# Performance work log

Measured on AMD Instinct MI355X. Metric: run time of the kernel, lower is better.

Reference implementation:

```python
"""One hybrid decoder layer (Hymba-style parallel head groups) over all SEQ positions.

Mixing sub-layer: adaLN-modulated pre-RMSNorm -> ONE combined input projection whose columns
are partitioned between a MoBA head group (8 heads) and an NSA head group (8 query heads, 2 KV
groups, three branches with their own K/V) -> per-head outputs concatenated -> ONE output projection
-> adaLN gate -> residual. Channel sub-layer: adaLN-modulated pre-RMSNorm -> SwiGLU FFN -> gate -> residual.
T5 relative-position bias (one table shared across layers) on all softmax logits except NSA's
compressed branch (which carries its own learned intra-block position embedding). QK-norm everywhere.

Inputs: x (BATCH, SEQ, D_MODEL), c (BATCH, D_MODEL), parameters stacked over DEPTH.
Output: (BATCH, SEQ, D_MODEL).
"""
import math
import jax, jax.numpy as jnp
from jax import lax
import numpy as np

D_MODEL = 1024
BATCH = 4
SEQ = 8192
DEPTH = 1

HEAD_DIM = 64
N_HEADS = D_MODEL // HEAD_DIM
H_A = N_HEADS // 2
H_B = N_HEADS - H_A
G_B = 2
R_B = H_B // G_B
BLK_A = 256
TOPK_A = 3
QC_A = 32
CMP_LEN = 32
CMP_STRIDE = 16
CMP_HIDDEN = 256
SEL_BLK = 64
SEL_TOPK = 16
WINDOW = 512
QC_B = 64
N_BUCKETS = 32
MAX_DIST = 128
FFN_HIDDEN = ((8 * D_MODEL // 3 + 255) // 256) * 256
ADA_CHUNKS = 6
PAD_MULT = 256
W_IN_COLS = 3 * H_A * HEAD_DIM + H_B * HEAD_DIM + 6 * G_B * HEAD_DIM + 3 * H_B
NEG = -1e30
BIG = 1e9
EPS = 1e-6


def rmsnorm(x, g):
    xf = x.astype(jnp.float32)
    y = xf * lax.rsqrt(jnp.mean(xf * xf, axis=-1, keepdims=True) + EPS)
    return (y * g.astype(jnp.float32)).astype(x.dtype)


def t5_bucket(dist):
    max_exact = N_BUCKETS // 2
    d = jnp.maximum(dist, 0)
    df = jnp.maximum(d, 1).astype(jnp.float32)
    large = max_exact + (jnp.log(df / max_exact) / math.log(MAX_DIST / max_exact)
                         * (N_BUCKETS - max_exact)).astype(jnp.int32)
    large = jnp.minimum(large, N_BUCKETS - 1)
    return jnp.where(d < max_exact, d, large)


def masked_softmax(logits, mask):
    z = jnp.where(mask, logits.astype(jnp.float32), NEG)
    p = jax.nn.softmax(z, axis=-1)
    return jnp.where(mask, p, 0.0)


def moba_attention(q, k, v, tab):
    B, H, Sp, D = q.shape
    nb = Sp // BLK_A
    n_sel = max(1, min(TOPK_A, nb - 1))
    scale = D ** -0.5
    kb = k.reshape(B, H, nb, BLK_A, D)
    vb = v.reshape(B, H, nb, BLK_A, D)
    kmean = jnp.mean(kb.astype(jnp.float32), axis=3)
    bi = jnp.arange(B)[:, None, None, None]
    hi = jnp.arange(H)[None, :, None, None]
    blk_ids = jnp.arange(nb)
    offs = jnp.arange(BLK_A)
    n_chunks = Sp // QC_A
    q_chunks = q.reshape(B, H, n_chunks, QC_A, D).transpose(2, 0, 1, 3, 4)

    def chunk(args):
        ci, qc = args
        pos_q = ci * QC_A + jnp.arange(QC_A)
        own = (ci * QC_A) // BLK_A
        s = jnp.einsum('bhqd,bhnd->bhqn', qc.astype(jnp.float32), kmean)
        s = jnp.where(blk_ids < own, s, -jnp.inf)
        top_s, top_i = lax.top_k(s, n_sel)
        sel_ok = jnp.isfinite(top_s)
        kg = kb[bi, hi, top_i]
        vg = vb[bi, hi, top_i]
        key_pos = top_i[..., None] * BLK_A + offs
        l_sel = jnp.einsum('bhqd,bhqnkd->bhqnk', qc, kg).astype(jnp.float32) * scale
        l_sel = l_sel + tab[hi[..., None], t5_bucket(pos_q[:, None, None] - key_pos)]
        l_sel = l_sel.reshape(B, H, QC_A, n_sel * BLK_A)
        m_sel = jnp.broadcast_to(sel_ok[..., None], (B, H, QC_A, n_sel, BLK_A)).reshape(B, H, QC_A, n_sel * BLK_A)
        k_own = lax.dynamic_slice_in_dim(k, own * BLK_A, BLK_A, axis=2)
        v_own = lax.dynamic_slice_in_dim(v, own * BLK_A, BLK_A, axis=2)
        own_pos = own * BLK_A + offs
        l_own = jnp.einsum('bhqd,bhkd->bhqk', qc, k_own).astype(jnp.float32) * scale
        l_own = l_own + tab[:, t5_bucket(pos_q[:, None] - own_pos[None, :])]
        m_own = jnp.broadcast_to(own_pos[None, :] <= pos_q[:, None], l_own.shape)
        p = masked_softmax(jnp.concatenate([l_sel, l_own], axis=-1),
                           jnp.concatenate([m_sel, m_own], axis=-1)).astype(v.dtype)
        p_sel, p_own = p[..., :n_sel * BLK_A], p[..., n_sel * BLK_A:]
        return (jnp.einsum('bhqk,bhqkd->bhqd', p_sel, vg.reshape(B, H, QC_A, n_sel * BLK_A, D))
                + jnp.einsum('bhqk,bhkd->bhqd', p_own, v_own))

    out = lax.map(chunk, (jnp.arange(n_chunks), q_chunks))
    return out.transpose(1, 0, 3, 2, 4).reshape(B, Sp, H * D)


def compress(kv, pe, w1, w2):
    B, G, Sp, D = kv.shape
    n_cmp = (Sp - CMP_LEN) // CMP_STRIDE + 1
    idx = jnp.arange(n_cmp)[:, None] * CMP_STRIDE + jnp.arange(CMP_LEN)[None, :]
    blocks = kv[:, :, idx] + pe
    hid = jax.nn.gelu(blocks.reshape(B, G, n_cmp, CMP_LEN * D) @ w1)
    return hid @ w2


def nsa_attention(q, k_cmp, v_cmp, k_sel, v_sel, k_win, v_win, gates, tab):
    B, G, R, Sp, D = q.shape
    scale = D ** -0.5
    n_cmp = k_cmp.shape[2]
    nb = Sp // SEL_BLK
    n_sel = min(SEL_TOPK, nb)
    cmp_end = jnp.arange(n_cmp) * CMP_STRIDE + CMP_LEN - 1
    cs = jnp.arange(n_cmp)[:, None] * CMP_STRIDE
    ss = jnp.arange(nb)[None, :] * SEL_BLK
    overlap = ((cs < ss + SEL_BLK) & (cs + CMP_LEN > ss)).astype(jnp.float32)
    ksb = k_sel.reshape(B, G, nb, SEL_BLK, D)
    vsb = v_sel.reshape(B, G, nb, SEL_BLK, D)
    k_win_p = jnp.pad(k_win, ((0, 0), (0, 0), (WINDOW, 0), (0, 0)))
    v_win_p = jnp.pad(v_win, ((0, 0), (0, 0), (WINDOW, 0), (0, 0)))
    bi = jnp.arange(B)[:, None, None, None]
    gi = jnp.arange(G)[None, :, None, None]
    hb = jnp.arange(H_B).reshape(1, G, R, 1, 1)
    blk_ids = jnp.arange(nb)
    offs = jnp.arange(SEL_BLK)
    win_offs = jnp.arange(WINDOW + QC_B)
    n_chunks = Sp // QC_B
    q_chunks = q.reshape(B, G, R, n_chunks, QC_B, D).transpose(3, 0, 1, 2, 4, 5)
    g_chunks = gates.reshape(B, G, R, n_chunks, QC_B, 3).transpose(3, 0, 1, 2, 4, 5)

    def chunk(args):
        ci, qc, gc = args
        pos_q = ci * QC_B + jnp.arange(QC_B)
        l_c = jnp.einsum('bgrqd,bgnd->bgrqn', qc, k_cmp).astype(jnp.float32) * scale
        p_c = masked_softmax(l_c, cmp_end[None, :] <= pos_q[:, None])
        o_c = jnp.einsum('bgrqn,bgnd->bgrqd', p_c.astype(v_cmp.dtype), v_cmp)
        imp = jnp.einsum('bgrqn,nj->bgqj', p_c, overlap)
        cur = pos_q // SEL_BLK
        ok = blk_ids[None, :] <= cur[:, None]
        forced = (blk_ids[None, :] == 0) | (blk_ids[None, :] == cur[:, None]) | (blk_ids[None, :] == cur[:, None] - 1)
        score = jnp.where(ok, jnp.where(forced, BIG, imp), -jnp.inf)
        top_s, top_i = lax.top_k(score, n_sel)
        sel_ok = jnp.isfinite(top_s)
        kg = ksb[bi, gi, top_i]
        vg = vsb[bi, gi, top_i]
        n_keys = n_sel * SEL_BLK
        key_pos = (top_i[..., None] * SEL_BLK + offs).reshape(B, G, QC_B, n_keys)
        l_s = jnp.einsum('bgrqd,bgqnkd->bgrqnk', qc, kg).reshape(B, G, R, QC_B, n_keys).astype(jnp.float32) * scale
        l_s = l_s + tab[hb, t5_bucket(pos_q[:, None] - key_pos)[:, :, None]]
        m_s = ((key_pos <= pos_q[:, None]) & jnp.repeat(sel_ok, SEL_BLK, axis=-1))[:, :, None]
        p_s = masked_softmax(l_s, m_s).astype(v_sel.dtype)
        o_s = jnp.einsum('bgrqk,bgqkd->bgrqd', p_s, vg.reshape(B, G, QC_B, n_keys, D))
        kw = lax.dynamic_slice_in_dim(k_win_p, ci * QC_B, WINDOW + QC_B, axis=2)
        vw = lax.dynamic_slice_in_dim(v_win_p, ci * QC_B, WINDOW + QC_B, axis=2)
        w_pos = ci * QC_B - WINDOW + win_offs
        dist = pos_q[:, None] - w_pos[None, :]
        m_w = (dist >= 0) & (dist < WINDOW) & (w_pos[None, :] >= 0)
        l_w = jnp.einsum('bgrqd,bgkd->bgrqk', qc, kw).astype(jnp.float32) * scale
        l_w = l_w + tab[:, t5_bucket(dist)].reshape(G, R, QC_B, WINDOW + QC_B)
        p_w = masked_softmax(l_w, m_w).astype(v_win.dtype)
        o_w = jnp.einsum('bgrqk,bgkd->bgrqd', p_w, vw)
        return gc[..., 0:1] * o_c + gc[..., 1:2] * o_s + gc[..., 2:3] * o_w

    out = lax.map(chunk, (jnp.arange(n_chunks), q_chunks, g_chunks))
    return out.transpose(1, 0, 4, 2, 3, 5).reshape(B, Sp, G * R * D)


def setup_inputs(seed: int = 0) -> dict:
    key = jax.random.key(seed)
    ks = jax.random.split(key, 24)
    L, D, DH = DEPTH, D_MODEL, HEAD_DIM

    def nrm(k, shape, s):
        return jax.random.normal(k, shape, jnp.float32) * s

    def gain(k, shape):
        return 1.0 + 0.05 * jax.random.normal(k, shape, jnp.float32)

    return {
        'x': nrm(ks[0], (BATCH, SEQ, D), 1.0),
        'c': nrm(ks[1], (BATCH, D), 1.0),
        'rel_bias': nrm(ks[2], (N_BUCKETS, N_HEADS), 0.5),
        'w_ada': nrm(ks[3], (L, D, ADA_CHUNKS * D), 0.5 * D ** -0.5),
        'b_ada': nrm(ks[4], (L, ADA_CHUNKS * D), 0.01),
        'g_mix': gain(ks[5], (L, D)),
        'w_in': nrm(ks[6], (L, D, W_IN_COLS), D ** -0.5),
        'q_norm_a': gain(ks[7], (L, DH)),
        'k_norm_a': gain(ks[8], (L, DH)),
        'q_norm_b': gain(ks[9], (L, DH)),
        'k_norm_cmp': gain(ks[10], (L, DH)),
        'k_norm_sel': gain(ks[11], (L, DH)),
        'k_norm_win': gain(ks[12], (L, DH)),
        'cmp_pe_k': nrm(ks[13], (L, CMP_LEN, DH), 0.5),
        'cmp_w1_k': nrm(ks[14], (L, CMP_LEN * DH, CMP_HIDDEN), (CMP_LEN * DH) ** -0.5),
        'cmp_w2_k': nrm(ks[15], (L, CMP_HIDDEN, DH), CMP_HIDDEN ** -0.5),
        'cmp_pe_v': nrm(ks[16], (L, CMP_LEN, DH), 0.5),
        'cmp_w1_v': nrm(ks[17], (L, CMP_LEN * DH, CMP_HIDDEN), (CMP_LEN * DH) ** -0.5),
        'cmp_w2_v': nrm(ks[18], (L, CMP_HIDDEN, DH), CMP_HIDDEN ** -0.5),
        'w_out': nrm(ks[19], (L, D, D), D ** -0.5),
        'g_ffn': gain(ks[20], (L, D)),
        'w_gu': nrm(ks[21], (L, D, 2 * FFN_HIDDEN), D ** -0.5),
        'w_down': nrm(ks[22], (L, FFN_HIDDEN, D), FFN_HIDDEN ** -0.5),
    }


def reference(x, c, rel_bias, w_ada, b_ada, g_mix, w_in, q_norm_a, k_norm_a, q_norm_b,
              k_norm_cmp, k_norm_sel, k_norm_win, cmp_pe_k, cmp_w1_k, cmp_w2_k,
              cmp_pe_v, cmp_w1_v, cmp_w2_v, w_out, g_ffn, w_gu, w_down):
    B, S, D = x.shape
    DH = HEAD_DIM
    Sp = -(-S // PAD_MULT) * PAD_MULT
    tab = rel_bias.T
    tab_a, tab_b = tab[:H_A], tab[H_A:]
    sizes = [H_A * DH] * 3 + [H_B * DH] + [G_B * DH] * 6 + [3 * H_B]
    split_at = [int(v) for v in np.cumsum(sizes)[:-1]]

    def heads_a(t):
        return t.reshape(B, Sp, H_A, DH).transpose(0, 2, 1, 3)

    def kv_heads(t):
        return t.reshape(B, Sp, G_B, DH).transpose(0, 2, 1, 3)

    for l in range(DEPTH):
        mod = jax.nn.silu(c) @ w_ada[l] + b_ada[l]
        sh_m, sc_m, gt_m, sh_f, sc_f, gt_f = jnp.split(mod, ADA_CHUNKS, axis=-1)
        h = rmsnorm(x, g_mix[l]) * (1.0 + sc_m[:, None]) + sh_m[:, None]
        h = jnp.pad(h, ((0, 0), (0, Sp - S), (0, 0)))
        proj = h @ w_in[l]
        qa, ka, va, qb, kc, vc, ksl, vsl, kwn, vwn, gl = jnp.split(proj, split_at, axis=-1)
        qa = rmsnorm(heads_a(qa), q_norm_a[l])
        ka = rmsnorm(heads_a(ka), k_norm_a[l])
        o_a = moba_attention(qa, ka, heads_a(va), tab_a)
        qb = rmsnorm(qb.reshape(B, Sp, G_B, R_B, DH).transpose(0, 2, 3, 1, 4), q_norm_b[l])
        k_cmp = rmsnorm(compress(kv_heads(kc), cmp_pe_k[l], cmp_w1_k[l], cmp_w2_k[l]), k_norm_cmp[l])
        v_cmp = compress(kv_heads(vc), cmp_pe_v[l], cmp_w1_v[l], cmp_w2_v[l])
        k_s = rmsnorm(kv_heads(ksl), k_norm_sel[l])
        k_w = rmsnorm(kv_heads(kwn), k_norm_win[l])
        gates = jax.nn.sigmoid(gl.reshape(B, Sp, G_B, R_B, 3).transpose(0, 2, 3, 1, 4))
        o_b = nsa_attention(qb, k_cmp, v_cmp, k_s, kv_heads(vsl), k_w, kv_heads(vwn), gates, tab_b)
        mix = jnp.concatenate([o_a, o_b], axis=-1)[:, :S]
        x = x + gt_m[:, None] * (mix @ w_out[l])
        h = rmsnorm(x, g_ffn[l]) * (1.0 + sc_f[:, None]) + sh_f[:, None]
        gate, up = jnp.split(h @ w_gu[l], 2, axis=-1)
        x = x + gt_f[:, None] * ((jax.nn.silu(gate) * up) @ w_down[l])
    return x
```

## Files before the change

kernel.hip:

```cpp
#include <hip/hip_runtime.h>
#include <hip/hip_cooperative_groups.h>
#include <cstdint>
#include <cstdio>
namespace cg = cooperative_groups;
#define HYBRID 0
namespace pg8 {
#define PG8_LAS __attribute__((address_space(3)))
typedef unsigned short bf16_t;
typedef short bf16x8 __attribute__((ext_vector_type(8)));
typedef float f32x4 __attribute__((ext_vector_type(4)));
typedef unsigned u32x4 __attribute__((ext_vector_type(4)));
constexpr int BM = 256, BK = 64, HALF = 128, HTB = HALF * BK * 2  , STAGE_BYTES = 8 * HTB, NXCD = 8, WGM = 8;

__host__ __device__ __forceinline__ int lds_byte(int r, int c) { const int st = (r >> 4) * 2 + (c >> 5), rr = r & 15, cc = c & 31, ob = rr * 64 + cc * 2; return st * 1024 + (ob ^ (((ob >> 9) & 1) << 5)); }
__host__ __device__ __forceinline__ void stage_rc(int b, int& R, int& C) { const int st = b / 1024, sb = b % 1024, swz = sb ^ (((sb >> 9) & 1) << 5); R = (st >> 1) * 16 + swz / 64; C = (st & 1) * 32 + (swz % 64) / 2; }
__host__ __device__ __forceinline__ int perm32(int rho) { const int n = rho >> 4, i = rho & 15; return 8 * (i >> 2) + 4 * n + (i & 3); }

struct Unit { int pm, pn; };
struct Gemm { const bf16_t* A; const bf16_t* Bt; int M, N, K; };

struct StaticOrder {
    int nM, nN, nwg, G, c;
    __host__ __device__ void init(int M, int N, int G_, int c_) { nM = M / BM; nN = N / BM; nwg = nM * nN; G = G_; c = c_; }
    __host__ __device__ bool next(int i, Unit& u) const {
        const long L = (long)i * G + c; if (L >= nwg) return false;
        int wgid = (int)L; { const int q = nwg / NXCD, r = nwg % NXCD, xcd = wgid % NXCD, off = wgid / NXCD; wgid = (xcd < r ? xcd * (q + 1) : r * (q + 1) + (xcd - r) * q) + off; }
        const int nig = WGM * nN, gid = wgid / nig, fm = gid * WGM, gsz = (nM - fm) < WGM ? (nM - fm) : WGM;
        u.pm = fm + ((wgid % nig) % gsz); u.pn = (wgid % nig) / gsz; return true;
    }
    __device__ __forceinline__ void a_ready(const Unit&) const {}
    __device__ __forceinline__ void done(const Unit&) const {}
};

__device__ __forceinline__ unsigned cvt_pk_bf16(float lo, float hi) { unsigned r; asm volatile("v_cvt_pk_bf16_f32 %0, %1, %2" : "=v"(r) : "v"(lo), "v"(hi)); return r; }
typedef float f32x2 __attribute__((ext_vector_type(2)));
template <class Epi, class Sched, bool ALIGN_EPI = false, bool SP2 = false>
__device__ __forceinline__ void gemm_phase(PG8_LAS unsigned char* lds, const Gemm g, const Sched& S, const Epi& E) {
    const int tid = threadIdx.x, wid = __builtin_amdgcn_readfirstlane(tid >> 6), lane = tid & 63, wr = wid >> 2, wc = wid & 3, fr = lane & 15, fq = lane >> 4;
    const int K = g.K, nt = K / BK;
    unsigned voffA[2], voffB[2];
#pragma unroll
    for (int i = 0; i < 2; ++i) { int R, C; stage_rc(tid * 16 + i * 8192, R, C); const int Rb = Epi::PERM ? ((R & ~31) + perm32(R & 31)) : R;
        voffA[i] = (unsigned)(R * K + C) * 2u; voffB[i] = (unsigned)(Rb * K + C) * 2u; }
    const size_t kstep = (size_t)(BK * 2);
    const size_t hstep = (size_t)HALF * K * 2;
    const size_t tstep = 2 * hstep;
    const unsigned ldsw = (unsigned)wid * 1024u;
    const int aoff = lds_byte(wr * 64 + fr, fq * 8), boff = lds_byte(wc * 32 + fr, fq * 8);
#define PG8_SA(b, h) (((b) * 2 + (h)) * HTB)
#define PG8_SB(b, h) ((4 + (b) * 2 + (h)) * HTB)
#define PG8_STAGE(bufoff, gbase, voff) do { _Pragma("unroll") for (int _i = 0; _i < 2; ++_i) \
        __builtin_amdgcn_global_load_lds((const unsigned*)((const char*)(gbase) + (voff)[_i]), (PG8_LAS unsigned*)(lds + (bufoff) + ldsw + _i * 8192), 16, 0, 0); } while (0)
#define PG8_LDA(dst, b, h) do { _Pragma("unroll") for (int m = 0; m < 4; ++m) _Pragma("unroll") for (int k = 0; k < 2; ++k) dst[m][k] = *(const PG8_LAS bf16x8*)(lds + PG8_SA(b, h) + aoff + m * 2048 + k * 1024); } while (0)
#define PG8_LDB(dst, b, h) do { _Pragma("unroll") for (int n = 0; n < 2; ++n) _Pragma("unroll") for (int k = 0; k < 2; ++k) dst[n][k] = *(const PG8_LAS bf16x8*)(lds + PG8_SB(b, h) + boff + n * 2048 + k * 1024); } while (0)
#define PG8_MMA(ai, bj, At, Bt) do { __builtin_amdgcn_s_setprio(1); _Pragma("unroll") for (int m = 0; m < 4; ++m) _Pragma("unroll") for (int n = 0; n < 2; ++n) _Pragma("unroll") for (int k = 0; k < 2; ++k) \
        acc[ai][bj][m][n] = __builtin_amdgcn_mfma_f32_16x16x32_bf16(Bt[n][k], At[m][k], acc[ai][bj][m][n], 0, 0, 0); __builtin_amdgcn_s_setprio(0); } while (0)
#define PG8_WAIT_V(n) asm volatile("s_waitcnt vmcnt(" #n ")" ::: "memory")
#define PG8_WAIT_L(n) asm volatile("s_waitcnt lgkmcnt(" #n ")" ::: "memory")
#define PG8_BAR __builtin_amdgcn_s_barrier()
#define PG8_SCHED __builtin_amdgcn_sched_barrier(0)
    Unit cur, nxt; int ui = 0;
    if (!S.next(0, cur)) return;
    f32x4 acc[2][2][4][2];
#pragma unroll
    for (int a = 0; a < 2; ++a)
#pragma unroll
        for (int b = 0; b < 2; ++b)
#pragma unroll
            for (int m = 0; m < 4; ++m)
#pragma unroll
                for (int n = 0; n < 2; ++n) acc[a][b][m][n] = (f32x4){0.f, 0.f, 0.f, 0.f};
    bf16x8 At[4][2], B0[2][2], B1[2][2];
    const char* cA = (const char*)g.A + (size_t)cur.pm * tstep; const char* cB = (const char*)g.Bt + (size_t)cur.pn * tstep;
    S.a_ready(cur);
    if constexpr (SP2) {
        PG8_STAGE(PG8_SB(0, 0), cB, voffB); PG8_STAGE(PG8_SB(0, 1), cB + hstep, voffB); PG8_STAGE(PG8_SA(0, 0), cA, voffA); PG8_STAGE(PG8_SA(0, 1), cA + hstep, voffA);
        if (wr == 1) PG8_BAR;
        PG8_WAIT_V(2); PG8_BAR;
        PG8_STAGE(PG8_SB(1, 0), cB + kstep, voffB); PG8_STAGE(PG8_SA(1, 0), cA + kstep, voffA); PG8_STAGE(PG8_SB(1, 1), cB + hstep + kstep, voffB);
        PG8_WAIT_V(6); PG8_BAR;
    } else {
        PG8_STAGE(PG8_SB(0, 0), cB, voffB); PG8_STAGE(PG8_SA(0, 0), cA, voffA); PG8_STAGE(PG8_SB(0, 1), cB + hstep, voffB); PG8_STAGE(PG8_SA(0, 1), cA + hstep, voffA);
        if (wr == 1) PG8_BAR;
        PG8_WAIT_V(4); PG8_BAR;
        PG8_STAGE(PG8_SB(1, 0), cB + kstep, voffB); PG8_STAGE(PG8_SA(1, 0), cA + kstep, voffA); PG8_STAGE(PG8_SB(1, 1), cB + hstep + kstep, voffB);
        PG8_WAIT_V(6); PG8_BAR;
    }
    for (;;) {
        const bool has_next = S.next(ui + 1, nxt);
        const char* nA = has_next ? (const char*)g.A + (size_t)nxt.pm * tstep : cA; const char* nB = has_next ? (const char*)g.Bt + (size_t)nxt.pn * tstep : cB;
        for (int t = 0; t < nt; t += 2) {
            const bool last = (t == nt - 2);
            const char* a1 = cA + (size_t)(t + 1) * kstep;
            const char* a2 = last ? nA : cA + (size_t)(t + 2) * kstep; const char* b2 = last ? nB : cB + (size_t)(t + 2) * kstep;
            const char* a3 = a2 + kstep; const char* b3 = b2 + kstep;
            if (last && has_next) S.a_ready(nxt);
            if constexpr (SP2) {
            PG8_LDB(B0, 0, 0); PG8_LDB(B1, 0, 1); PG8_SCHED; PG8_LDA(At, 0, 0); PG8_STAGE(PG8_SA(1, 1), a1 + hstep, voffA);
            PG8_WAIT_V(8); PG8_WAIT_L(0); PG8_BAR; PG8_MMA(0, 0, At, B0); PG8_MMA(0, 1, At, B1); PG8_BAR; PG8_SCHED;
            PG8_LDA(At, 0, 1); PG8_STAGE(PG8_SB(0, 0), b2, voffB); PG8_STAGE(PG8_SB(0, 1), b2 + hstep, voffB); PG8_STAGE(PG8_SA(0, 0), a2, voffA);
            PG8_WAIT_V(8); PG8_WAIT_L(0); PG8_BAR; PG8_MMA(1, 0, At, B0); PG8_MMA(1, 1, At, B1); PG8_BAR; PG8_SCHED;
            PG8_LDB(B0, 1, 0); PG8_LDB(B1, 1, 1); PG8_SCHED; PG8_LDA(At, 1, 0); PG8_STAGE(PG8_SA(0, 1), a2 + hstep, voffA);
            PG8_WAIT_V(8); PG8_WAIT_L(0); PG8_BAR; PG8_MMA(0, 0, At, B0); PG8_MMA(0, 1, At, B1); PG8_BAR; PG8_SCHED;
            PG8_LDA(At, 1, 1); PG8_STAGE(PG8_SB(1, 0), b3, voffB); PG8_STAGE(PG8_SB(1, 1), b3 + hstep, voffB); PG8_STAGE(PG8_SA(1, 0), a3, voffA);
            PG8_WAIT_V(8); PG8_WAIT_L(0); PG8_BAR; PG8_MMA(1, 0, At, B0); PG8_MMA(1, 1, At, B1); PG8_BAR; PG8_SCHED;
            } else {
            PG8_LDB(B0, 0, 0); PG8_SCHED; PG8_LDA(At, 0, 0); PG8_STAGE(PG8_SA(1, 1), a1 + hstep, voffA);
            PG8_WAIT_L(8); PG8_BAR; PG8_WAIT_L(0); PG8_MMA(0, 0, At, B0); PG8_BAR; PG8_SCHED;
            PG8_LDB(B1, 0, 1); PG8_STAGE(PG8_SB(0, 0), b2, voffB);
            PG8_BAR; PG8_WAIT_L(0); PG8_MMA(0, 1, At, B1); PG8_BAR;
            PG8_LDA(At, 0, 1); PG8_STAGE(PG8_SA(0, 0), a2, voffA);
            PG8_BAR; PG8_WAIT_L(0); PG8_MMA(1, 0, At, B0); PG8_BAR; PG8_SCHED;
            PG8_STAGE(PG8_SB(0, 1), b2 + hstep, voffB);
            PG8_WAIT_V(6); PG8_BAR; PG8_MMA(1, 1, At, B1); PG8_BAR;
            PG8_LDB(B0, 1, 0); PG8_SCHED; PG8_LDA(At, 1, 0); PG8_STAGE(PG8_SA(0, 1), a2 + hstep, voffA);
            PG8_WAIT_L(8); PG8_BAR; PG8_WAIT_L(0); PG8_MMA(0, 0, At, B0); PG8_BAR; PG8_SCHED;
            PG8_LDB(B1, 1, 1); PG8_STAGE(PG8_SB(1, 0), b3, voffB);
            PG8_BAR; PG8_WAIT_L(0); PG8_MMA(0, 1, At, B1); PG8_BAR;
            PG8_LDA(At, 1, 1); PG8_STAGE(PG8_SA(1, 0), a3, voffA);
            PG8_BAR; PG8_WAIT_L(0); PG8_MMA(1, 0, At, B0); PG8_BAR; PG8_SCHED;
            PG8_STAGE(PG8_SB(1, 1), b3 + hstep, voffB);
            PG8_WAIT_V(6); PG8_BAR; PG8_MMA(1, 1, At, B1); PG8_BAR;
            }
        }
        if constexpr (ALIGN_EPI) { if (wr == 0) PG8_BAR; }
        if constexpr (!Epi::AFTER_DRAIN) { E(acc, cur, wr, wc, fr, fq); S.done(cur); }
        if (!has_next) break;
#pragma unroll
        for (int a = 0; a < 2; ++a)
#pragma unroll
            for (int b = 0; b < 2; ++b)
#pragma unroll
                for (int m = 0; m < 4; ++m)
#pragma unroll
                    for (int n = 0; n < 2; ++n) acc[a][b][m][n] = (f32x4){0.f, 0.f, 0.f, 0.f};
        cur = nxt; cA = nA; cB = nB; ++ui;
        if constexpr (ALIGN_EPI) { if (wr == 1) PG8_BAR; }
    }
    PG8_WAIT_V(0);
    if constexpr (!ALIGN_EPI) { if (wr == 0) PG8_BAR; }
    PG8_BAR;
    if constexpr (Epi::AFTER_DRAIN) { E.fused(acc, cur, wr, wc, fr, fq, lds, wid, lane); S.done(cur); }
#undef PG8_SA
#undef PG8_SB
#undef PG8_STAGE
#undef PG8_LDA
#undef PG8_LDB
#undef PG8_MMA
#undef PG8_WAIT_V
#undef PG8_WAIT_L
#undef PG8_BAR
#undef PG8_SCHED
}
}
namespace pg8 {
typedef unsigned u32x2v __attribute__((ext_vector_type(2)));
constexpr int TOK_S = 8192;
constexpr float QK_EPS = 1e-6f;
constexpr float C2 = 0.125f * 1.4426950408889634f;
__device__ __forceinline__ float sigmoid_fast(float v) { return 1.f / (1.f + __expf(-v)); }
__device__ __forceinline__ float silu_fast(float v) { return v / (1.f + __expf(-v)); }

struct EpiInProj {
    static constexpr bool PERM = true, AFTER_DRAIN = false;
    bf16_t* qkv;
    float* gates;
    float* kmean_part;
    const float *qna, *kna, *qnb, *knsel, *knwin;
    __device__ __forceinline__ void operator()(const f32x4 (&acc)[2][2][4][2], const Unit& u, int wr, int wc, int fr, int fq) const {
        const int slot = u.pn * 4 + wc;
        if (slot > 44) return;
        const int b = u.pm >> 5, blk = u.pm & 31, pos0 = blk * 256 + wr * 64 + fr;
        if (slot == 44) {
            if (fq < 3) {
#pragma unroll
                for (int ai = 0; ai < 2; ++ai)
#pragma unroll
                    for (int m = 0; m < 4; ++m) { const size_t tok = (size_t)b * TOK_S + pos0 + ai * HALF + m * 16; float* gp = gates + tok * 24 + 8 * fq;
                        const f32x4 v0 = acc[ai][0][m][0], v1 = acc[ai][0][m][1];
                        *(f32x4*)gp = (f32x4){sigmoid_fast(v0[0]), sigmoid_fast(v0[1]), sigmoid_fast(v0[2]), sigmoid_fast(v0[3])};
                        *(f32x4*)(gp + 4) = (f32x4){sigmoid_fast(v1[0]), sigmoid_fast(v1[1]), sigmoid_fast(v1[2]), sigmoid_fast(v1[3])}; }
            }
            return;
        }
        const float* gain = nullptr; float qscale = 1.f; bool is_ka = false; bf16_t* dst;
        constexpr size_t BIG = (size_t)4 * 8 * TOK_S * 64, SMALL = (size_t)4 * 2 * TOK_S * 64;
        if (slot < 32) { const int kind = slot >> 3, head = slot & 7; dst = qkv + kind * BIG + ((size_t)(b * 8 + head) * TOK_S) * 64;
            if (kind == 0) { gain = qna; qscale = C2; } else if (kind == 1) { gain = kna; is_ka = true; } else if (kind == 3) { gain = qnb; qscale = C2; } }
        else { const int kind = (slot - 32) >> 1, g = slot & 1; dst = qkv + 4 * BIG + kind * SMALL + ((size_t)(b * 2 + g) * TOK_S) * 64;
            if (kind == 2) gain = knsel; else if (kind == 4) gain = knwin; }
        float gv[16];
#pragma unroll
        for (int i = 0; i < 16; ++i) gv[i] = gain ? gain[(i >> 3) * 32 + 8 * fq + (i & 7)] * qscale : 1.f;
        float cs[16];
#pragma unroll
        for (int i = 0; i < 16; ++i) cs[i] = 0.f;
#pragma unroll
        for (int ai = 0; ai < 2; ++ai)
#pragma unroll
            for (int m = 0; m < 4; ++m) {
                float v[16];
#pragma unroll
                for (int bj = 0; bj < 2; ++bj)
#pragma unroll
                    for (int n = 0; n < 2; ++n)
#pragma unroll
                        for (int j = 0; j < 4; ++j) v[bj * 8 + n * 4 + j] = acc[ai][bj][m][n][j];
                if (gain) { float ss = 0.f;
#pragma unroll
                    for (int i = 0; i < 16; ++i) ss += v[i] * v[i];
                    ss += __shfl_xor(ss, 16); ss += __shfl_xor(ss, 32);
                    const float rs = rsqrtf(ss * (1.f / 64.f) + QK_EPS);
#pragma unroll
                    for (int i = 0; i < 16; ++i) v[i] *= rs * gv[i]; }
                if (is_ka) {
#pragma unroll
                    for (int i = 0; i < 16; ++i) cs[i] += v[i]; }
                bf16_t* rp = dst + (size_t)(pos0 + ai * HALF + m * 16) * 64 + 8 * fq;
                u32x4 w0, w1;
                w0.x = cvt_pk_bf16(v[0], v[1]); w0.y = cvt_pk_bf16(v[2], v[3]); w0.z = cvt_pk_bf16(v[4], v[5]); w0.w = cvt_pk_bf16(v[6], v[7]);
                w1.x = cvt_pk_bf16(v[8], v[9]); w1.y = cvt_pk_bf16(v[10], v[11]); w1.z = cvt_pk_bf16(v[12], v[13]); w1.w = cvt_pk_bf16(v[14], v[15]);
                *(u32x4*)rp = w0; *(u32x4*)(rp + 32) = w1;
            }
        if (is_ka) {
#pragma unroll
            for (int i = 0; i < 16; ++i) { float s = cs[i]; s += __shfl_xor(s, 1); s += __shfl_xor(s, 2); s += __shfl_xor(s, 4); s += __shfl_xor(s, 8); cs[i] = s; }
            if (fr == 0) { float* kp = kmean_part + ((size_t)((b * 8 + (slot & 7)) * 32 + blk) * 2 + wr) * 64 + 8 * fq;
                *(f32x4*)kp = (f32x4){cs[0], cs[1], cs[2], cs[3]}; *(f32x4*)(kp + 4) = (f32x4){cs[4], cs[5], cs[6], cs[7]};
                *(f32x4*)(kp + 32) = (f32x4){cs[8], cs[9], cs[10], cs[11]}; *(f32x4*)(kp + 36) = (f32x4){cs[12], cs[13], cs[14], cs[15]}; }
        }
    }
};
struct EpiOutProj {
    static constexpr bool PERM = false, AFTER_DRAIN = false;
    const float* x; float* out; const float* gt;
    __device__ __forceinline__ void operator()(const f32x4 (&acc)[2][2][4][2], const Unit& u, int wr, int wc, int fr, int fq) const {
        const int b = u.pm >> 5; const int col0 = u.pn * BM + wc * 32 + 4 * fq; const float* gtb = gt + (size_t)b * 6144;
#pragma unroll
        for (int bj = 0; bj < 2; ++bj)
#pragma unroll
            for (int n = 0; n < 2; ++n) { const int c = col0 + bj * HALF + n * 16; const f32x4 g4 = *(const f32x4*)(gtb + c);
#pragma unroll
                for (int ai = 0; ai < 2; ++ai)
#pragma unroll
                    for (int m = 0; m < 4; ++m) { const size_t off = (size_t)(u.pm * BM + ai * HALF + wr * 64 + m * 16 + fr) * 1024 + c;
                        const f32x4 xv = *(const f32x4*)(x + off); *(f32x4*)(out + off) = xv + g4 * acc[ai][bj][m][n]; } }
    }
};
struct EpiGateUp {
    static constexpr bool PERM = true, AFTER_DRAIN = false;
    bf16_t* act;
    __device__ __forceinline__ void operator()(const f32x4 (&acc)[2][2][4][2], const Unit& u, int wr, int wc, int fr, int fq) const {
        const int h0 = u.pn * 128 + wc * 32 + 8 * fq;
#pragma unroll
        for (int ai = 0; ai < 2; ++ai)
#pragma unroll
            for (int m = 0; m < 4; ++m) { const size_t row = (size_t)(u.pm * BM + ai * HALF + wr * 64 + m * 16 + fr);
                const f32x4 g0 = acc[ai][0][m][0], g1 = acc[ai][0][m][1], u0 = acc[ai][1][m][0], u1 = acc[ai][1][m][1];
                u32x4 w;
                w.x = cvt_pk_bf16(silu_fast(g0[0]) * u0[0], silu_fast(g0[1]) * u0[1]); w.y = cvt_pk_bf16(silu_fast(g0[2]) * u0[2], silu_fast(g0[3]) * u0[3]);
                w.z = cvt_pk_bf16(silu_fast(g1[0]) * u1[0], silu_fast(g1[1]) * u1[1]); w.w = cvt_pk_bf16(silu_fast(g1[2]) * u1[2], silu_fast(g1[3]) * u1[3]);
                *(u32x4*)(act + row * 2816 + h0) = w; }
    }
};
struct EpiDown {
    static constexpr bool PERM = false, AFTER_DRAIN = false;
    float* out; const float* gt;
    __device__ __forceinline__ void operator()(const f32x4 (&acc)[2][2][4][2], const Unit& u, int wr, int wc, int fr, int fq) const {
        const int b = u.pm >> 5; const int col0 = u.pn * BM + wc * 32 + 4 * fq; const float* gtb = gt + (size_t)b * 6144;
#pragma unroll
        for (int bj = 0; bj < 2; ++bj)
#pragma unroll
            for (int n = 0; n < 2; ++n) { const int c = col0 + bj * HALF + n * 16; const f32x4 g4 = *(const f32x4*)(gtb + c);
#pragma unroll
                for (int ai = 0; ai < 2; ++ai)
#pragma unroll
                    for (int m = 0; m < 4; ++m) { const size_t off = (size_t)(u.pm * BM + ai * HALF + wr * 64 + m * 16 + fr) * 1024 + c;
                        const f32x4 xv = *(const f32x4*)(out + off); *(f32x4*)(out + off) = xv + g4 * acc[ai][bj][m][n]; } }
    }
};
}
constexpr int NWAVES = 8, NTHREADS = 512;
constexpr int BATCH = 4, SEQ = 8192, DM = 1024, TOK = BATCH * SEQ, NIN = 2840, NIN_PAD = 3072, FF = 2816, NCMP = 511;
constexpr size_t MiB = 1u << 20;
constexpr size_t WS_CTL = 0, CTL_ZERO_BYTES = 64 * 1024;
constexpr size_t WS_MODP = 1 * MiB;
constexpr size_t WS_MOD = 2 * MiB;
constexpr size_t WS_CBP = 2 * MiB + 512 * 1024;
constexpr size_t WS_KMP = 3 * MiB;
constexpr size_t WS_BIAS2 = 4 * MiB;
constexpr size_t WS_SSP = 449 * MiB;
constexpr size_t WS_WIN = 6 * MiB, WS_WOUT = 12 * MiB, WS_WGU = 14 * MiB, WS_WDN = 25 * MiB;
constexpr size_t WS_W1K = 31 * MiB, WS_W1V = 32 * MiB, WS_W2K = 33 * MiB, WS_W2V = 33 * MiB + 64 * 1024;
constexpr size_t WS_KCMP = 34 * MiB, WS_VCMP = 35 * MiB;
constexpr size_t WS_GATES = 36 * MiB;
constexpr size_t WS_H = 40 * MiB;
constexpr size_t WS_MIX = 104 * MiB;
constexpr size_t WS_QKV = 168 * MiB;
constexpr size_t WS_ACT = WS_QKV;
constexpr size_t WS_END = 344 * MiB;
constexpr size_t WS_PARTO = 344 * MiB;
constexpr size_t WS_PARTL = 444 * MiB;
constexpr size_t WS_SELG = 448 * MiB;
constexpr size_t QKV_BIG = (size_t)4 * 8 * SEQ * 64, QKV_SMALL = (size_t)4 * 2 * SEQ * 64;
constexpr int RING_BYTES = 131072, LDS_BYTES = 147456;
constexpr int N_PHASES = 10;

#define GAS __attribute__((address_space(1)))
#define LAS __attribute__((address_space(3)))
typedef unsigned short bf16;
typedef unsigned v4u __attribute__((ext_vector_type(4)));
typedef float f32x4 __attribute__((ext_vector_type(4)));
#define LDS_WAIT() asm volatile("s_waitcnt lgkmcnt(0)" ::: "memory")
#define VM_WAIT() asm volatile("s_waitcnt vmcnt(0)" ::: "memory")
__device__ __forceinline__ unsigned f2bf(float f) { unsigned u = __builtin_bit_cast(unsigned, f); return (u + 0x7fffu + ((u >> 16) & 1u)) >> 16; }
__device__ __forceinline__ unsigned pk2(float lo, float hi) { return f2bf(lo) | (f2bf(hi) << 16); }
__device__ __forceinline__ float bf2f(bf16 v) { return __builtin_bit_cast(float, (unsigned)v << 16); }
__device__ __forceinline__ float wave_sum(float v) {
#pragma unroll
    for (int o = 1; o < 64; o <<= 1) v += __shfl_xor(v, o);
    return v;
}
struct Args { const float* in[23]; float* out; unsigned char* ws; int ph_lo, ph_hi; };
struct Frame { LAS unsigned char* lds; int tid, lane, wave, vcu, G; };

struct MapId { __device__ __forceinline__ size_t off(int n, int k, int K) const { return (size_t)n * K + k; } };
struct MapWin { __device__ __forceinline__ size_t off(int n, int k, int K) const { const int s = n >> 6, d = n & 63; return (size_t)(256 * (s >> 2) + 128 * (d >> 5) + 32 * (s & 3) + (d & 31)) * K + k; } };
struct MapWgu { __device__ __forceinline__ size_t off(int n, int k, int K) const { const int up = n >= FF, hdn = up ? n - FF : n; return (size_t)(256 * (hdn >> 7) + 128 * up + (hdn & 127)) * K + k; } };
struct MapFrag { __device__ __forceinline__ size_t off(int n, int k, int K) const { return ((size_t)((k >> 4) * 8 + (n >> 5)) * 64 + ((k >> 3) & 1) * 32 + (n & 31)) * 8 + (k & 7); } };
template <class Map>
__device__ __forceinline__ void transpose_item(const float* __restrict__ W, int K, int N, bf16* WT, LAS float* scr, int item, int lane, const Map& map) {
    const int nblk = (N + 63) / 64, kb = item / nblk, nb = item % nblk, k0 = 64 * kb, n0 = 64 * nb;
    const int nc = n0 + 4 * (lane & 15); const bool nin = nc < N;
    f32x4 v[16];
#pragma unroll
    for (int i = 0; i < 16; ++i) { const int kk = 4 * i + (lane >> 4); v[i] = nin ? *(const GAS f32x4*)(W + (size_t)(k0 + kk) * N + nc) : (f32x4){0.f, 0.f, 0.f, 0.f}; }
#pragma unroll
    for (int i = 0; i < 16; ++i) { const int kk = 4 * i + (lane >> 4); LAS float* d = scr + (4 * (lane & 15)) * 68 + kk; d[0] = v[i][0]; d[68] = v[i][1]; d[136] = v[i][2]; d[204] = v[i][3]; }
    LDS_WAIT(); asm volatile("" ::: "memory");
    const int c = lane & 7;
#pragma unroll
    for (int j = 0; j < 8; ++j) { const int n = (lane >> 3) + 8 * j; const LAS float* s = scr + n * 68 + 8 * c;
        const f32x4 a = *(const LAS f32x4*)s, bq = *(const LAS f32x4*)(s + 4);
        v4u o; o.x = pk2(a[0], a[1]); o.y = pk2(a[2], a[3]); o.z = pk2(bq[0], bq[1]); o.w = pk2(bq[2], bq[3]);
        if (n0 + n < N) *(GAS v4u*)(WT + map.off(n0 + n, k0 + 8 * c, K)) = o; }
    LDS_WAIT(); asm volatile("" ::: "memory");
}
__device__ __forceinline__ float silu_acc(float v) { return v / (1.f + expf(-v)); }
__device__ __forceinline__ void phase_prologue_a(Frame& F, const Args& a) {
    LAS float* scr = (LAS float*)(F.lds + F.wave * 17408);
    const int gw = F.vcu * NWAVES + F.wave, NGW = F.G * NWAVES;
    unsigned char* ws = a.ws;
    constexpr int I_IN = (DM / 64) * ((NIN + 63) / 64), I_OUT = (DM / 64) * (DM / 64), I_GU = (DM / 64) * (2 * FF / 64), I_DN = (FF / 64) * (DM / 64), I_W1 = (2048 / 64) * (256 / 64), I_W2 = (256 / 64) * (64 / 64);
    constexpr int NITEMS = I_IN + I_OUT + I_GU + I_DN + 2 * I_W1 + 2 * I_W2;
    for (int it = gw; it < NITEMS; it += NGW) {
        int r = it;
        if (r < I_IN) { transpose_item(a.in[6], DM, NIN, (bf16*)(ws + WS_WIN), scr, r, F.lane, MapWin()); continue; } r -= I_IN;
        if (r < I_OUT) { transpose_item(a.in[19], DM, DM, (bf16*)(ws + WS_WOUT), scr, r, F.lane, MapId()); continue; } r -= I_OUT;
        if (r < I_GU) { transpose_item(a.in[21], DM, 2 * FF, (bf16*)(ws + WS_WGU), scr, r, F.lane, MapWgu()); continue; } r -= I_GU;
        if (r < I_DN) { transpose_item(a.in[22], FF, DM, (bf16*)(ws + WS_WDN), scr, r, F.lane, MapId()); continue; } r -= I_DN;
        if (r < I_W1) { transpose_item(a.in[14], 2048, 256, (bf16*)(ws + WS_W1K), scr, r, F.lane, MapFrag()); continue; } r -= I_W1;
        if (r < I_W1) { transpose_item(a.in[17], 2048, 256, (bf16*)(ws + WS_W1V), scr, r, F.lane, MapFrag()); continue; } r -= I_W1;
        if (r < I_W2) { transpose_item(a.in[15], 256, 64, (bf16*)(ws + WS_W2K), scr, r, F.lane, MapId()); continue; } r -= I_W2;
        transpose_item(a.in[18], 256, 64, (bf16*)(ws + WS_W2V), scr, r, F.lane, MapId());
    }
    const float* c = a.in[1]; const float* w_ada = a.in[3]; float* modp = (float*)(ws + WS_MODP);
    for (int t = NGW - 1 - gw; t < 96 * 8; t += NGW) { const int cg_ = t % 96, ks = t / 96; const int n = cg_ * 64 + F.lane;
        float acc0 = 0.f, acc1 = 0.f, acc2 = 0.f, acc3 = 0.f;
#pragma unroll
        for (int i = 0; i < 8; ++i) { const int idx = F.lane + 64 * i, bb = idx >> 7, kk = idx & 127; scr[kk * 4 + bb] = silu_acc(c[bb * DM + ks * 128 + kk]); }
        LDS_WAIT(); asm volatile("" ::: "memory");
#pragma unroll 8
        for (int k = 0; k < 128; ++k) { const float w = w_ada[(size_t)(ks * 128 + k) * 6144 + n]; const f32x4 sv = *(const LAS f32x4*)(scr + 4 * k);
            acc0 += sv[0] * w; acc1 += sv[1] * w; acc2 += sv[2] * w; acc3 += sv[3] * w; }
        LDS_WAIT(); asm volatile("" ::: "memory");
        float* o = modp + (size_t)ks * 4 * 6144 + n; o[0] = acc0; o[6144] = acc1; o[2 * 6144] = acc2; o[3 * 6144] = acc3; }
    float* cbp = (float*)(ws + WS_CBP);
    for (int t = NGW / 2 - 1 - gw; t >= 0 && t < 256; t += NGW) { const int kv = t & 1, cg_ = (t >> 1) & 3, ic = t >> 3; const int n = cg_ * 64 + F.lane;
        const float* pe = kv ? a.in[16] : a.in[13]; const float* w1 = kv ? a.in[17] : a.in[14]; float acc = 0.f;
#pragma unroll 8
        for (int i = ic * 64; i < ic * 64 + 64; ++i) acc += pe[i] * w1[(size_t)i * 256 + n];
        cbp[(ic * 2 + kv) * 256 + n] = acc; }
}
__device__ __forceinline__ void norm_rows(Frame& F, const float* in, const f32x4 (&gs)[4], const f32x4 (&sh)[4], bf16* out) {
#pragma unroll 4
    for (int i = 0; i < 16; ++i) { const int row = F.vcu * 128 + F.wave * 16 + i;
        const GAS f32x4* xr = (const GAS f32x4*)(in + (size_t)row * DM) + F.lane;
        f32x4 v[4]; float ss = 0.f;
#pragma unroll
        for (int j = 0; j < 4; ++j) { v[j] = xr[64 * j]; ss += (v[j].x * v[j].x + v[j].y * v[j].y) + (v[j].z * v[j].z + v[j].w * v[j].w); }
        const float rs = rsqrtf(wave_sum(ss) * (1.f / DM) + 1e-6f);
        GAS unsigned long long* o8 = (GAS unsigned long long*)(out + (size_t)row * DM) + F.lane;
#pragma unroll
        for (int j = 0; j < 4; ++j) { const f32x4 y = v[j] * rs * gs[j] + sh[j]; o8[64 * j] = (unsigned long long)pk2(y.x, y.y) | ((unsigned long long)pk2(y.z, y.w) << 32); } }
}
__device__ __forceinline__ void phase_prologue_b(Frame& F, const Args& a) {
    unsigned char* ws = a.ws; const float* modp = (const float*)(ws + WS_MODP); const float* b_ada = a.in[4];
    if (F.wave == 0 && F.vcu < 96) { const int n = F.vcu * 64 + F.lane; float* mod = (float*)(ws + WS_MOD);
        for (int b = 0; b < 4; ++b) { float s = 0.f;
#pragma unroll
            for (int ks = 0; ks < 8; ++ks) s += modp[((size_t)ks * 4 + b) * 6144 + n];
            mod[b * 6144 + n] = s + b_ada[n]; } }
    const int b = F.vcu >> 6; const float* g = a.in[5];
    f32x4 gs[4], sh[4];
#pragma unroll
    for (int j = 0; j < 4; ++j) { const int c0 = 4 * F.lane + 256 * j; f32x4 s0 = {0.f, 0.f, 0.f, 0.f}, s1 = {0.f, 0.f, 0.f, 0.f};
#pragma unroll
        for (int ks = 0; ks < 8; ++ks) { s0 += *(const f32x4*)(modp + ((size_t)ks * 4 + b) * 6144 + c0); s1 += *(const f32x4*)(modp + ((size_t)ks * 4 + b) * 6144 + DM + c0); }
        s0 += *(const f32x4*)(b_ada + c0); s1 += *(const f32x4*)(b_ada + DM + c0);
        sh[j] = s0; gs[j] = *(const f32x4*)(g + c0) * (s1 + 1.0f); }
    norm_rows(F, a.in[0], gs, sh, (bf16*)(ws + WS_H));
}
__device__ __forceinline__ void phase_norm2(Frame& F, const Args& a) {
    unsigned char* ws = a.ws; const int b = F.vcu >> 6; const float* mod = (const float*)(ws + WS_MOD) + (size_t)b * 6144; const float* g = a.in[20];
    f32x4 gs[4], sh[4];
#pragma unroll
    for (int j = 0; j < 4; ++j) { const int c0 = 4 * F.lane + 256 * j; sh[j] = *(const f32x4*)(mod + 3 * DM + c0); gs[j] = *(const f32x4*)(g + c0) * (*(const f32x4*)(mod + 4 * DM + c0) + 1.0f); }
    norm_rows(F, a.out, gs, sh, (bf16*)(ws + WS_H));
}

__device__ __forceinline__ void phase_bias2(Frame& F, const Args& a) {
    unsigned char* ws = a.ws; const float* mod = (const float*)(ws + WS_MOD); const bf16* wt = (const bf16*)(ws + WS_WGU); float* bias2 = (float*)(ws + WS_BIAS2);
    const int gw = F.vcu * NWAVES + F.wave, NGW = F.G * NWAVES;
    f32x4 sh[4][4];
#pragma unroll
    for (int bb = 0; bb < 4; ++bb)
#pragma unroll
        for (int j = 0; j < 4; ++j) sh[bb][j] = *(const f32x4*)(mod + (size_t)bb * 6144 + 3 * DM + 16 * F.lane + 4 * j);
    for (int c = gw; c < 2 * FF; c += NGW) {
        const v4u w0 = *(const GAS v4u*)(wt + (size_t)c * DM + 16 * F.lane), w1 = *(const GAS v4u*)(wt + (size_t)c * DM + 16 * F.lane + 8);
        const unsigned wu[8] = {w0.x, w0.y, w0.z, w0.w, w1.x, w1.y, w1.z, w1.w};
        float s[4] = {0.f, 0.f, 0.f, 0.f};
#pragma unroll
        for (int j = 0; j < 4; ++j) { const float e0 = __builtin_bit_cast(float, wu[2 * j] << 16), e1 = __builtin_bit_cast(float, wu[2 * j] & 0xffff0000u), e2 = __builtin_bit_cast(float, wu[2 * j + 1] << 16), e3 = __builtin_bit_cast(float, wu[2 * j + 1] & 0xffff0000u);
#pragma unroll
            for (int bb = 0; bb < 4; ++bb) s[bb] += (sh[bb][j][0] * e0 + sh[bb][j][1] * e1) + (sh[bb][j][2] * e2 + sh[bb][j][3] * e3); }
#pragma unroll
        for (int bb = 0; bb < 4; ++bb) { const float t = wave_sum(s[bb]); if (F.lane == 0) bias2[(size_t)bb * 2 * FF + c] = t; }
    }
}
#define XB_TMO      128
#define XB_XCNT(j)  (256  + 64 * (j))
#define XB_XSUB(j)  (1280 + 64 * (j))
#define XB_XGEN(j)  (2304 + 64 * (j))
#define XB_TOP      3328
#define XB_TOPGEN   3392
#define XCD_BAR_WORDS 3456
#define XB_SPIN_CAP (1u << 18)

__device__ __forceinline__ unsigned xb_ld(unsigned* p)              { return __hip_atomic_load(p, __ATOMIC_RELAXED, __HIP_MEMORY_SCOPE_AGENT); }
__device__ __forceinline__ unsigned xb_add(unsigned* p, unsigned v) { return __hip_atomic_fetch_add(p, v, __ATOMIC_RELAXED, __HIP_MEMORY_SCOPE_AGENT); }
__device__ __forceinline__ unsigned xb_xcc_id() { return (unsigned)__builtin_amdgcn_s_getreg((3 << 11) | 20) & 0xFu; }
#define XB_SPIN(cond, bar) do { unsigned _sp = 0; while (cond) { __builtin_amdgcn_s_sleep(1); \
    if ((++_sp & 255u) == 0u) { if (xb_ld(&(bar)[XB_TMO])) break; if (_sp > XB_SPIN_CAP) { atomicAdd(&(bar)[XB_TMO], 1u); break; } } } } while (0)

struct XcdBarrier {
    unsigned* bar; unsigned x;
    volatile LAS unsigned* st;
};

__device__ __forceinline__ XcdBarrier xcd_barrier_post(unsigned* bar, volatile LAS unsigned* st) {
    XcdBarrier b; b.bar = bar; b.x = xb_xcc_id(); b.st = st;
    if (threadIdx.x == 0) (void)xb_add(&bar[XB_XCNT(b.x)], 1u);
    return b;
}
__device__ __forceinline__ void xcd_barrier_complete(unsigned* bar, unsigned x, unsigned& nloc, unsigned& nx) {
    const unsigned G = gridDim.x * gridDim.y * gridDim.z;
    unsigned sum, cnt, mine, sp = 0u;
    for (;;) {
        sum = 0u; cnt = 0u; mine = 0u;
#pragma unroll
        for (unsigned j = 0; j < 16; ++j) { const unsigned c = xb_ld(&bar[XB_XCNT(j)]); sum += c; cnt += (c > 0u) ? 1u : 0u; mine = (j == x) ? c : mine; }
        if (sum == G) break;
        __builtin_amdgcn_s_sleep(1);
        if ((++sp & 255u) == 0u) { if (xb_ld(&bar[XB_TMO])) break; if (sp > XB_SPIN_CAP) { atomicAdd(&bar[XB_TMO], 1u); break; } }
    }
    nloc = mine > 0u ? mine : 1u; nx = cnt > 0u ? cnt : 1u;
}

__device__ __forceinline__ void xcd_barrier(const XcdBarrier& b) {
    asm volatile("s_waitcnt vmcnt(0)" ::: "memory");
    __syncthreads();
    if (threadIdx.x == 0) {
        unsigned* bar = b.bar;
        __builtin_amdgcn_s_waitcnt(0);
        unsigned nloc = b.st[0], nx = b.st[1];
        if (nloc == 0u) { xcd_barrier_complete(bar, b.x, nloc, nx); b.st[0] = nloc; b.st[1] = nx; }
        const unsigned old = xb_add(&bar[XB_XSUB(b.x)], 1u);
        const unsigned gen = old / nloc;
        if (old + 1u == (gen + 1u) * nloc) {
            __builtin_amdgcn_fence(__ATOMIC_RELEASE, "agent");
            asm volatile("s_waitcnt vmcnt(0)" ::: "memory");
            const unsigned og = xb_add(&bar[XB_TOP], 1u);
            const unsigned tg = og / nx;
            if (og + 1u == (tg + 1u) * nx) xb_add(&bar[XB_TOPGEN], 1u);
            else XB_SPIN(xb_ld(&bar[XB_TOPGEN]) == tg, bar);
            __builtin_amdgcn_fence(__ATOMIC_ACQUIRE, "agent");
            xb_add(&bar[XB_XGEN(b.x)], 1u);
            asm volatile("s_waitcnt vmcnt(0)" ::: "memory");
        } else {
            XB_SPIN(xb_ld(&bar[XB_XGEN(b.x)]) == gen, bar);
            __builtin_amdgcn_fence(__ATOMIC_ACQUIRE, "agent");
            asm volatile("s_waitcnt vmcnt(0)" ::: "memory");
        }
    }
    __syncthreads();
}
#define ATT_NS att
#ifndef ATT_ABL
#define ATT_ABL 0
#endif
#ifndef ATT_STAGGER
#define ATT_STAGGER 0
#endif
namespace ATT_NS {
using bf16x8 = __attribute__((ext_vector_type(8))) short;
using s16x4 = __attribute__((ext_vector_type(4))) short;
using f32x16 = __attribute__((ext_vector_type(16))) float;
using u32x4 = __attribute__((ext_vector_type(4))) unsigned;
typedef LAS const char* lds_cptr;
typedef short v4i16_t __attribute__((ext_vector_type(4)));
constexpr int SLOT = 16384, NSLOT = 4, LDS_OST = 65536, LDS_LUT = 98304, LDS_IMP = 100352, LDS_SELM = 133120, LDS_MISC = 134144, LDS_WSF = 134400, LDS_ATT_END = 136448;
constexpr float LOG2E = 1.4426950408889634f;
#define MFMA32(a, b, c) __builtin_amdgcn_mfma_f32_32x32x16_bf16(a, b, c, 0, 0, 0)
#define ATT_WAIT_BAR(N) asm volatile("s_waitcnt vmcnt(" #N ") lgkmcnt(0)\n\ts_barrier" ::: "memory")
__device__ __forceinline__ void glds16(const void* gsrc, unsigned lds_dst) { unsigned keep;
    asm volatile("s_mov_b32 %0, m0\n\ts_mov_b32 m0, %2\n\ts_nop 0\n\tglobal_load_lds_dwordx4 %1, off\n\ts_mov_b32 m0, %0" : "=&s"(keep) : "v"(gsrc), "s"(lds_dst) : "memory"); }
typedef float f32x2_t __attribute__((ext_vector_type(2))); typedef __bf16 bf16x2_t __attribute__((ext_vector_type(2)));
__device__ __forceinline__ unsigned cvtpk(float lo, float hi) { f32x2_t v = {lo, hi}; bf16x2_t b = __builtin_convertvector(v, bf16x2_t); return __builtin_bit_cast(unsigned, b); }
__device__ __forceinline__ s16x4 vtr(lds_cptr p) { return __builtin_bit_cast(s16x4, __builtin_amdgcn_ds_read_tr16_b64_v4i16((LAS v4i16_t*)p)); }
__device__ __forceinline__ int t5_bucket(int d) {
    if (d < 16) return d;
    int b = 16;
    b += (d >= 19); b += (d >= 21); b += (d >= 24); b += (d >= 27); b += (d >= 31); b += (d >= 35); b += (d >= 40); b += (d >= 46);
    b += (d >= 52); b += (d >= 59); b += (d >= 67); b += (d >= 77); b += (d >= 87); b += (d >= 99); b += (d >= 113);
    return b;
}
struct Ctx { LAS char* lds; int wid; int lane, r32, hi; };
__device__ __forceinline__ int fresh_lane() { int l; asm volatile("v_mbcnt_lo_u32_b32 %0, -1, 0\n\tv_mbcnt_hi_u32_b32 %0, -1, %0" : "=v"(l)); return l; }
__device__ __forceinline__ Ctx make_ctx(LAS unsigned char* lds, int tid) {
    Ctx c; c.lds = (LAS char*)lds; c.wid = __builtin_amdgcn_readfirstlane(tid >> 6); c.lane = tid & 63; c.r32 = c.lane & 31; c.hi = c.lane >> 5; return c;
}
template <bool HASV, class QK, class SM>
__device__ __forceinline__ void run_stream(const Ctx& c, const bf16* Kb, const bf16* Vb, int t0, int t1, QK&& qk, SM&& sm) {
    const int n = t1 - t0; if (n <= 0) return;
    const int lane = fresh_lane(), r32 = lane & 31, hi = lane >> 5; const unsigned lds0 = (unsigned)(uintptr_t)c.lds;
    const bf16* ks = Kb + (lane * 64 + c.wid * 8); const bf16* vs = Vb + ((16 * (c.wid & 3) + (lane >> 2)) * 64 + (c.wid >> 2) * 32 + (lane & 3) * 8);
    const unsigned kdst = lds0 + c.wid * 1024, vdst = lds0 + 8192 + c.wid * 1024;
    const lds_cptr kp0 = (lds_cptr)c.lds + hi * 1024 + r32 * 16;
    const lds_cptr vp0 = (lds_cptr)c.lds + 8192 + ((lane >> 4) & 1) * 32 + (lane & 3) * 8 + (4 * hi + ((lane & 15) >> 2)) * 64;
#define ATT_ISSUE(t, so) do { if (ATT_ABL & 4) break; glds16(ks + (size_t)(t) * 4096, (unsigned)__builtin_amdgcn_readfirstlane(kdst + (so))); if (HASV) glds16(vs + (size_t)(t) * 4096, (unsigned)__builtin_amdgcn_readfirstlane(vdst + (so))); } while (0)
    ATT_ISSUE(t0, 0); if (n > 1) ATT_ISSUE(t0 + 1, SLOT);
    const bool late = ATT_STAGGER && __builtin_amdgcn_readfirstlane(c.wid) >= 4;
    f32x16 s0 = {}, s1 = {};
    int slot = 0, slotp = 3 * SLOT, slot2 = 2 * SLOT;
    if (!late) {
        for (int i = 0; i < n; ++i) {
            if (i + 1 < n) { if (HASV) ATT_WAIT_BAR(2); else ATT_WAIT_BAR(1); } else ATT_WAIT_BAR(0);
            if (i + 2 < n) ATT_ISSUE(t0 + i + 2, slot2);
            if (!(ATT_ABL & 1)) qk(t0 + i, kp0 + slot, s0, s1); if (!(ATT_ABL & 2)) sm(t0 + i, vp0 + slot, s0, s1);
            slot = (slot == 3 * SLOT) ? 0 : slot + SLOT; slot2 = (slot2 == 3 * SLOT) ? 0 : slot2 + SLOT;
        }
    } else {
        for (int i = 0; i < n; ++i) {
            if (i + 1 < n) { if (HASV) ATT_WAIT_BAR(2); else ATT_WAIT_BAR(1); } else ATT_WAIT_BAR(0);
            if (i + 2 < n) ATT_ISSUE(t0 + i + 2, slot2);
            if (i > 0 && !(ATT_ABL & 2)) sm(t0 + i - 1, vp0 + slotp, s0, s1);
            if (!(ATT_ABL & 1)) qk(t0 + i, kp0 + slot, s0, s1);
            slotp = slot; slot = (slot == 3 * SLOT) ? 0 : slot + SLOT; slot2 = (slot2 == 3 * SLOT) ? 0 : slot2 + SLOT;
        }
        if (!(ATT_ABL & 2)) sm(t0 + n - 1, vp0 + slotp, s0, s1);
    }
    asm volatile("s_waitcnt lgkmcnt(0)\n\ts_barrier" ::: "memory");
#undef ATT_ISSUE
}
template <class FN1, class FN2>
__device__ __forceinline__ void run_stream_pairs(const Ctx& c, const bf16* Kb, const bf16* Vb, int t0, int t1, FN1&& fn1, FN2&& fn2) {
    const int n = t1 - t0; if (n <= 0) return;
    const int lane = fresh_lane(), r32 = lane & 31, hi = lane >> 5; const unsigned lds0 = (unsigned)(uintptr_t)c.lds;
    const bf16* ks = Kb + (lane * 64 + c.wid * 8); const bf16* vs = Vb + ((16 * (c.wid & 3) + (lane >> 2)) * 64 + (c.wid >> 2) * 32 + (lane & 3) * 8);
    const unsigned kdst = lds0 + c.wid * 1024, vdst = lds0 + 8192 + c.wid * 1024;
    const lds_cptr kp0 = (lds_cptr)c.lds + hi * 1024 + r32 * 16;
    const lds_cptr vp0 = (lds_cptr)c.lds + 8192 + ((lane >> 4) & 1) * 32 + (lane & 3) * 8 + (4 * hi + ((lane & 15) >> 2)) * 64;
#define ATT_ISSUE1(t, so) do { glds16(ks + (size_t)(t) * 4096, (unsigned)__builtin_amdgcn_readfirstlane(kdst + (so))); glds16(vs + (size_t)(t) * 4096, (unsigned)__builtin_amdgcn_readfirstlane(vdst + (so))); } while (0)
    ATT_ISSUE1(t0, 0); if (n > 1) ATT_ISSUE1(t0 + 1, SLOT);
    int base = 0;
    for (int i = 0; i < n; i += 2) {
        ATT_WAIT_BAR(0);
        const int nb = 2 * SLOT - base;
        if (i + 2 < n) ATT_ISSUE1(t0 + i + 2, nb); if (i + 3 < n) ATT_ISSUE1(t0 + i + 3, nb + SLOT);
        if (i + 1 < n) fn2(t0 + i, kp0 + base, vp0 + base, kp0 + base + SLOT, vp0 + base + SLOT); else fn1(t0 + i, kp0 + base, vp0 + base);
        base = nb;
    }
    asm volatile("s_waitcnt lgkmcnt(0)\n\ts_barrier" ::: "memory");
#undef ATT_ISSUE1
}
__device__ __forceinline__ void qk_tile(f32x16& s0, f32x16& s1, lds_cptr kp, const bf16x8 (&qr)[4]) {
    bf16x8 kf[8];
#pragma unroll
    for (int d0 = 0; d0 < 4; ++d0) { kf[2 * d0] = *(const LAS bf16x8*)(kp + d0 * 2048); kf[2 * d0 + 1] = *(const LAS bf16x8*)(kp + d0 * 2048 + 512); }
    const f32x16 z = {};
    s0 = MFMA32(kf[0], qr[0], z); s1 = MFMA32(kf[1], qr[0], z);
#pragma unroll
    for (int d0 = 1; d0 < 4; ++d0) { s0 = MFMA32(kf[2 * d0], qr[d0], s0); s1 = MFMA32(kf[2 * d0 + 1], qr[d0], s1); }
}
template <bool MASK>
__device__ __forceinline__ void pv_tile(f32x16 (&o)[2], lds_cptr vp, const f32x16& p0, const f32x16& p1, unsigned mask) {
    if (ATT_ABL & 8) { o[0][0] += p0[0] + p1[5]; return; }
    u32x4 pw0 = {cvtpk(p0[0], p0[1]), cvtpk(p0[2], p0[3]), cvtpk(p0[4], p0[5]), cvtpk(p0[6], p0[7])}, pw1 = {cvtpk(p0[8], p0[9]), cvtpk(p0[10], p0[11]), cvtpk(p0[12], p0[13]), cvtpk(p0[14], p0[15])};
    u32x4 pw2 = {cvtpk(p1[0], p1[1]), cvtpk(p1[2], p1[3]), cvtpk(p1[4], p1[5]), cvtpk(p1[6], p1[7])}, pw3 = {cvtpk(p1[8], p1[9]), cvtpk(p1[10], p1[11]), cvtpk(p1[12], p1[13]), cvtpk(p1[14], p1[15])};
    if (MASK) { pw0 &= mask; pw1 &= mask; pw2 &= mask; pw3 &= mask; }
    if (ATT_ABL & 64) { o[0] = MFMA32(__builtin_bit_cast(bf16x8, pw0), __builtin_bit_cast(bf16x8, pw1), o[0]); o[1] = MFMA32(__builtin_bit_cast(bf16x8, pw2), __builtin_bit_cast(bf16x8, pw3), o[1]); return; }
    s16x4 vlo[8], vhi[8];
#pragma unroll
    for (int i = 0; i < 8; ++i) { vlo[i] = vtr(vp + ((i >> 2) * 4096 + (i & 3) * 1024)); vhi[i] = vtr(vp + ((i >> 2) * 4096 + (i & 3) * 1024 + 512)); }
#define ATT_VFR(i) (bf16x8){vlo[i][0], vlo[i][1], vlo[i][2], vlo[i][3], vhi[i][0], vhi[i][1], vhi[i][2], vhi[i][3]}
    o[0] = MFMA32(__builtin_bit_cast(bf16x8, pw0), ATT_VFR(0), o[0]); o[1] = MFMA32(__builtin_bit_cast(bf16x8, pw0), ATT_VFR(4), o[1]);
    o[0] = MFMA32(__builtin_bit_cast(bf16x8, pw1), ATT_VFR(1), o[0]); o[1] = MFMA32(__builtin_bit_cast(bf16x8, pw1), ATT_VFR(5), o[1]);
    o[0] = MFMA32(__builtin_bit_cast(bf16x8, pw2), ATT_VFR(2), o[0]); o[1] = MFMA32(__builtin_bit_cast(bf16x8, pw2), ATT_VFR(6), o[1]);
    o[0] = MFMA32(__builtin_bit_cast(bf16x8, pw3), ATT_VFR(3), o[0]); o[1] = MFMA32(__builtin_bit_cast(bf16x8, pw3), ATT_VFR(7), o[1]);
#undef ATT_VFR
}
__device__ __forceinline__ float rowsum32(const f32x16& p0, const f32x16& p1) { if (ATT_ABL & 32) return p0[0]; float a = p0[0] + p1[0], b = p0[1] + p1[1];
#pragma unroll
    for (int r = 2; r < 16; r += 2) { a += p0[r]; asm volatile("" : "+v"(a)); b += p0[r + 1]; asm volatile("" : "+v"(b)); a += p1[r]; asm volatile("" : "+v"(a)); b += p1[r + 1]; asm volatile("" : "+v"(b)); }
    return a + b; }
__device__ __forceinline__ void hook_exp(f32x16& s0, f32x16& s1) {
    if (ATT_ABL & 16) return;
#pragma unroll
    for (int r = 0; r < 16; ++r) { s0[r] = __builtin_amdgcn_exp2f(s0[r]); s1[r] = __builtin_amdgcn_exp2f(s1[r]); } }
__device__ __forceinline__ void hook_general(f32x16& s0, f32x16& s1, int base, int win, const LAS float* lut, bool pred) {
    const int inval = 114;
    asm volatile("" : "+v"(base));
#pragma unroll
    for (int r = 0; r < 16; ++r) { const int d0 = base - ((r & 3) + 8 * (r >> 2)), d1 = d0 - 32;
        const int i0 = (pred && (unsigned)d0 < (unsigned)win) ? min(d0, 113) : inval, i1 = (pred && (unsigned)d1 < (unsigned)win) ? min(d1, 113) : inval;
        s0[r] = __builtin_amdgcn_exp2f(s0[r] + lut[i0]); s1[r] = __builtin_amdgcn_exp2f(s1[r] + lut[i1]); } }
__device__ __forceinline__ void hook_cmp(f32x16& s0, f32x16& s1, int nrel  , float cb) {
    asm volatile("" : "+v"(nrel));
#pragma unroll
    for (int r = 0; r < 16; ++r) { const int c0 = (r & 3) + 8 * (r >> 2);
        s0[r] = __builtin_amdgcn_exp2f(s0[r] + ((c0 <= nrel) ? cb : -INFINITY)); s1[r] = __builtin_amdgcn_exp2f(s1[r] + ((c0 + 32 <= nrel) ? cb : -INFINITY)); } }
__device__ __forceinline__ void row_factors(const Ctx& c, float f, float (&fr)[16]) {
    const int lane = fresh_lane(), r32 = lane & 31, hi = lane >> 5; LAS float* wsf = (LAS float*)(c.lds + LDS_WSF) + c.wid * 64;
    asm volatile("s_waitcnt lgkmcnt(0)" ::: "memory");
    if (hi == 0) wsf[r32] = f;
    asm volatile("s_waitcnt lgkmcnt(0)" ::: "memory");
#pragma unroll
    for (int r = 0; r < 16; ++r) fr[r] = wsf[(r & 3) + 8 * (r >> 2) + 4 * hi];
    asm volatile("s_waitcnt lgkmcnt(0)" ::: "memory");
}
__device__ __forceinline__ float pair_sum(float v) { auto rr = __builtin_amdgcn_permlane32_swap(__float_as_uint(v), __float_as_uint(v), false, false); return __uint_as_float(rr[0]) + __uint_as_float(rr[1]); }
template <class RowOff>
__device__ __forceinline__ void store_rows(const Ctx& c, const f32x16 (&o)[2], bf16* dst, RowOff&& rowoff) {
    LAS bf16* stg = (LAS bf16*)(c.lds + LDS_OST) + c.wid * 2048;
    const int lane = fresh_lane(), r32 = lane & 31, hi = lane >> 5;
#pragma unroll
    for (int r = 0; r < 16; ++r) { const int orow = (r & 3) + 8 * (r >> 2) + 4 * hi;
#pragma unroll
        for (int d0 = 0; d0 < 2; ++d0) stg[orow * 64 + d0 * 32 + r32] = (bf16)f2bf(o[d0][r]); }
    asm volatile("s_waitcnt lgkmcnt(0)" ::: "memory");
#pragma unroll
    for (int i = 0; i < 4; ++i) { const int row = i * 8 + (lane >> 3), ch = lane & 7; const u32x4 v = *(const LAS u32x4*)(stg + row * 64 + ch * 8); *(u32x4*)(dst + rowoff(row) + ch * 8) = v; }
    asm volatile("s_waitcnt lgkmcnt(0)" ::: "memory");
}
struct AttnPtrs { const bf16* qkv; const float* kmp; const float* gates; const bf16* kcmp; const bf16* vcmp; const float* rel_bias; bf16* mix; unsigned* selg; bf16* part_o; float* part_l; };

__device__ __forceinline__ unsigned moba_gate32(const AttnPtrs& P, int b, int h, int i, const bf16x8 (&qr)[4], int r32, int hi) {
    unsigned selmask = 0u;
    if (i > 0) {
        bf16x8 kmf[4];
        const float* kp = P.kmp + ((size_t)((b * 8 + h) * 32 + r32) * 2) * 64;
#pragma unroll
        for (int d0 = 0; d0 < 4; ++d0) { const f32x4 a0 = *(const f32x4*)(kp + d0 * 16 + hi * 8), a1 = *(const f32x4*)(kp + d0 * 16 + hi * 8 + 4), b0 = *(const f32x4*)(kp + 64 + d0 * 16 + hi * 8), b1 = *(const f32x4*)(kp + 64 + d0 * 16 + hi * 8 + 4);
            const f32x4 m0 = (a0 + b0) * (1.f / 256.f), m1 = (a1 + b1) * (1.f / 256.f);
            u32x4 w = {cvtpk(m0[0], m0[1]), cvtpk(m0[2], m0[3]), cvtpk(m1[0], m1[1]), cvtpk(m1[2], m1[3])}; kmf[d0] = __builtin_bit_cast(bf16x8, w); }
        f32x16 sg = {};
#pragma unroll
        for (int d0 = 0; d0 < 4; ++d0) sg = MFMA32(kmf[d0], qr[d0], sg);
        float v[16];
#pragma unroll
        for (int r = 0; r < 16; ++r) v[r] = ((r & 3) + 8 * (r >> 2) + 4 * hi < i) ? sg[r] : -INFINITY;
#pragma unroll
        for (int it = 0; it < 3; ++it) {
            float m = v[0]; int jb = 4 * hi;
#pragma unroll
            for (int r = 1; r < 16; ++r) { const int j = (r & 3) + 8 * (r >> 2) + 4 * hi; if (v[r] > m) { m = v[r]; jb = j; } }
            auto rm = __builtin_amdgcn_permlane32_swap(__float_as_uint(m), __float_as_uint(m), false, false);
            auto rj = __builtin_amdgcn_permlane32_swap((unsigned)jb, (unsigned)jb, false, false);
            const float mo = __uint_as_float(hi ? rm[0] : rm[1]); const int jo = (int)(hi ? rj[0] : rj[1]);
            const bool mine = (m > mo) || (m == mo && jb < jo);
            const float mw = mine ? m : mo; const int jw = mine ? jb : jo;
            if (mw > -INFINITY) { selmask |= 1u << jw;
#pragma unroll
                for (int r = 0; r < 16; ++r) if ((r & 3) + 8 * (r >> 2) + 4 * hi == jw) v[r] = -INFINITY; }
        }
    }
    return selmask;
}
__device__ __forceinline__ void moba_gate_phase(const AttnPtrs& P, int vcu, int G, int tid) {
    const int lane = tid & 63, r32 = lane & 31, hi = lane >> 5; const int wid = __builtin_amdgcn_readfirstlane(tid >> 6);
    for (int task = vcu * 8 + wid; task < 8192; task += G * 8) { const int w = task & 7, i = (task >> 3) & 31, bh = task >> 8; const int qpos = 256 * i + 32 * w + r32;
        const bf16* QA = P.qkv + ((size_t)bh * SEQ) * 64;
        bf16x8 qr[4];
#pragma unroll
        for (int d0 = 0; d0 < 4; ++d0) qr[d0] = *(const bf16x8*)(QA + (size_t)qpos * 64 + d0 * 16 + hi * 8);
        const unsigned m = moba_gate32(P, bh >> 3, bh & 7, i, qr, r32, hi);
        if (hi == 0) P.selg[(size_t)bh * SEQ + qpos] = m; }
}
__device__ __forceinline__ void moba_lut(const Ctx& c, const AttnPtrs& P, int h) {
    LAS float* lut = (LAS float*)(c.lds + LDS_LUT);
    if (threadIdx.x < 115) lut[threadIdx.x] = (threadIdx.x == 114) ? -INFINITY : (P.rel_bias[t5_bucket(threadIdx.x) * 16 + h] - P.rel_bias[31 * 16 + h]) * LOG2E;
}
__device__ __forceinline__ void moba_past_item(const Ctx& c, const AttnPtrs& P, int b, int h, int j) {
    const int bh = b * 8 + h, tid = threadIdx.x;
    const bf16* QA = P.qkv + ((size_t)bh * SEQ) * 64; const bf16* KA = QA + QKV_BIG + (size_t)256 * j * 64; const bf16* VA = QA + 2 * QKV_BIG + (size_t)256 * j * 64;
    moba_lut(c, P, h);
    const LAS float* lut = (const LAS float*)(c.lds + LDS_LUT);
    { const int lane = fresh_lane(); const unsigned lds0 = (unsigned)(uintptr_t)c.lds;
      const bf16* ks = KA + (lane * 64 + c.wid * 8); const bf16* vs = VA + ((16 * (c.wid & 3) + (lane >> 2)) * 64 + (c.wid >> 2) * 32 + (lane & 3) * 8);
#pragma unroll
      for (int tt = 0; tt < 4; ++tt) { glds16(ks + tt * 4096, (unsigned)__builtin_amdgcn_readfirstlane(lds0 + c.wid * 1024 + tt * SLOT)); glds16(vs + tt * 4096, (unsigned)__builtin_amdgcn_readfirstlane(lds0 + 8192 + c.wid * 1024 + tt * SLOT)); } }
    LAS unsigned short* list = (LAS unsigned short*)(c.lds + LDS_IMP);
    LAS unsigned* wcnt = (LAS unsigned*)(c.lds + LDS_MISC) + 8;
    const unsigned* sg = P.selg + (size_t)bh * SEQ;
    int total = 0;
    for (int base = (j + 1) * 256; base < SEQ; base += 512) {
        const int q = base + tid; const unsigned m = (q < SEQ) ? sg[q] : 0u; const bool sel = (m >> j) & 1u;
        const unsigned long long bal = __ballot(sel);
        if ((tid & 63) == 0) wcnt[c.wid] = (unsigned)__popcll(bal);
        asm volatile("s_waitcnt vmcnt(0) lgkmcnt(0)\n\ts_barrier" ::: "memory");
        int off = total, tot = 0;
#pragma unroll
        for (int w = 0; w < 8; ++w) { const int v = (int)wcnt[w]; off += (w < c.wid) ? v : 0; tot += v; }
        if (sel) list[off + __popcll(bal & ((1ull << (tid & 63)) - 1ull))] = (unsigned short)(q | (__popc(m & ((1u << j) - 1u)) << 13));
        total += tot;
        asm volatile("s_waitcnt lgkmcnt(0)\n\ts_barrier" ::: "memory");
    }
    total = __builtin_amdgcn_readfirstlane(total);
    { const int npad = (32 - (total & 31)) & 31; if (tid < npad) list[total + tid] = 0xFFFFu; }
    const int nchunks = (total + 31) >> 5;
    asm volatile("s_waitcnt vmcnt(0) lgkmcnt(0)\n\ts_barrier" ::: "memory");
    for (int ch = c.wid; ch < nchunks; ch += 8) {
        const int lane = fresh_lane(), r32 = lane & 31, hi = lane >> 5;
        const lds_cptr kp0 = (lds_cptr)c.lds + hi * 1024 + r32 * 16;
        const lds_cptr vp0 = (lds_cptr)c.lds + 8192 + ((lane >> 4) & 1) * 32 + (lane & 3) * 8 + (4 * hi + ((lane & 15) >> 2)) * 64;
        const unsigned e = list[32 * ch + r32]; const bool valid = e != 0xFFFFu; const int q = valid ? (int)(e & 0x1FFFu) : SEQ - 1;
        bf16x8 qr[4];
#pragma unroll
        for (int d0 = 0; d0 < 4; ++d0) qr[d0] = *(const bf16x8*)(QA + (size_t)q * 64 + d0 * 16 + hi * 8);
        asm volatile("" : "+v"(qr[0]), "+v"(qr[1]), "+v"(qr[2]), "+v"(qr[3]));
        const bool anynear = __any(valid && (q >> 8) == j + 1);
        f32x16 o[2]; o[0] = f32x16{}; o[1] = f32x16{}; float l_reg = 0.f;
#pragma unroll 1
        for (int tt = 0; tt < 4; ++tt) { f32x16 s0, s1; qk_tile(s0, s1, kp0 + tt * SLOT, qr);
            if (anynear) hook_general(s0, s1, q - (256 * j + 64 * tt) - 4 * hi, 1 << 30, lut, true); else hook_exp(s0, s1);
            l_reg += rowsum32(s0, s1);
            pv_tile<false>(o, vp0 + tt * SLOT, s0, s1, 0u); }
        const float L = pair_sum(l_reg);
        if (hi == 0 && valid) P.part_l[((size_t)bh * SEQ + q) * 3 + (e >> 13)] = L;
        LAS bf16* stg = (LAS bf16*)(c.lds + LDS_OST) + c.wid * 2048;
#pragma unroll
        for (int r = 0; r < 16; ++r) { const int orow = (r & 3) + 8 * (r >> 2) + 4 * hi;
#pragma unroll
            for (int d0 = 0; d0 < 2; ++d0) stg[orow * 64 + d0 * 32 + r32] = (bf16)f2bf(o[d0][r]); }
        asm volatile("s_waitcnt lgkmcnt(0)" ::: "memory");
#pragma unroll
        for (int it = 0; it < 4; ++it) { const int row = it * 8 + (lane >> 3), chn = lane & 7; const unsigned e2 = list[32 * ch + row];
            const u32x4 v = *(const LAS u32x4*)(stg + row * 64 + chn * 8);
            if (e2 != 0xFFFFu) *(u32x4*)(P.part_o + (((size_t)bh * SEQ + (e2 & 0x1FFFu)) * 3 + (e2 >> 13)) * 64 + chn * 8) = v; }
        asm volatile("s_waitcnt lgkmcnt(0)" ::: "memory");
    }
    asm volatile("s_waitcnt lgkmcnt(0)\n\ts_barrier" ::: "memory");
}
__device__ __forceinline__ void moba_own_item(const Ctx& c, const AttnPtrs& P, int b, int h, int i) {
    const int bh = b * 8 + h; const int q0 = 256 * i + 32 * c.wid, qpos = q0 + c.r32;
    const bf16* QA = P.qkv + ((size_t)bh * SEQ) * 64; const bf16* KA = QA + QKV_BIG; const bf16* VA = QA + 2 * QKV_BIG;
    bf16x8 qr[4];
#pragma unroll
    for (int d0 = 0; d0 < 4; ++d0) qr[d0] = *(const bf16x8*)(QA + (size_t)qpos * 64 + d0 * 16 + c.hi * 8);
    asm volatile("" : "+v"(qr[0]), "+v"(qr[1]), "+v"(qr[2]), "+v"(qr[3]));
    moba_lut(c, P, h);
    const LAS float* lut = (const LAS float*)(c.lds + LDS_LUT);
    asm volatile("s_waitcnt lgkmcnt(0)\n\ts_barrier" ::: "memory");
    f32x16 o[2]; o[0] = f32x16{}; o[1] = f32x16{}; float l_reg = 0.f;
    run_stream<true>(c, KA, VA, 4 * i, 4 * i + 4,
        [&](int t, lds_cptr kp, f32x16& s0, f32x16& s1) { if (q0 + 31 - 64 * t < 0) return; qk_tile(s0, s1, kp, qr); },
        [&](int t, lds_cptr vp, f32x16& s0, f32x16& s1) { const int key0 = 64 * t; if (q0 + 31 - key0 < 0) return;
            hook_general(s0, s1, qpos - key0 - 4 * c.hi, 1 << 30, lut, true); l_reg += rowsum32(s0, s1); pv_tile<false>(o, vp, s0, s1, 0u); });
    const float Lown = pair_sum(l_reg);
    const int lane = fresh_lane(), r32 = lane & 31, hi = lane >> 5;
    LAS float* stgf = (LAS float*)c.lds + c.wid * 2048;
    LAS float* wsf = (LAS float*)(c.lds + LDS_WSF) + c.wid * 64;
#pragma unroll
    for (int r = 0; r < 16; ++r) { const int orow = (r & 3) + 8 * (r >> 2) + 4 * hi;
#pragma unroll
        for (int d0 = 0; d0 < 2; ++d0) stgf[orow * 64 + d0 * 32 + r32] = o[d0][r]; }
    if (hi == 0) wsf[r32] = Lown;
    asm volatile("s_waitcnt lgkmcnt(0)" ::: "memory");
#pragma unroll
    for (int it = 0; it < 4; ++it) { const int row = it * 8 + (lane >> 3), chn = lane & 7; const int q = 256 * i + 32 * c.wid + row;
        const size_t qi = (size_t)bh * SEQ + q; const int ns = __popc(P.selg[qi]);
        float Lt = wsf[row]; f32x4 a0 = *(const LAS f32x4*)(stgf + row * 64 + chn * 8), a1 = *(const LAS f32x4*)(stgf + row * 64 + chn * 8 + 4);
#pragma unroll
        for (int sidx = 0; sidx < 3; ++sidx) if (sidx < ns) { Lt += P.part_l[qi * 3 + sidx]; const u32x4 pv = *(const u32x4*)(P.part_o + (qi * 3 + sidx) * 64 + chn * 8);
            a0 += (f32x4){__uint_as_float(pv.x << 16), __uint_as_float(pv.x & 0xffff0000u), __uint_as_float(pv.y << 16), __uint_as_float(pv.y & 0xffff0000u)};
            a1 += (f32x4){__uint_as_float(pv.z << 16), __uint_as_float(pv.z & 0xffff0000u), __uint_as_float(pv.w << 16), __uint_as_float(pv.w & 0xffff0000u)}; }
        const float inv = 1.f / Lt; a0 *= inv; a1 *= inv;
        const u32x4 w = {cvtpk(a0[0], a0[1]), cvtpk(a0[2], a0[3]), cvtpk(a1[0], a1[1]), cvtpk(a1[2], a1[3])};
        *(u32x4*)(P.mix + ((size_t)b * SEQ + q) * DM + h * 64 + chn * 8) = w; }
    asm volatile("s_waitcnt lgkmcnt(0)\n\ts_barrier" ::: "memory");
}

__device__ __forceinline__ void nsa_item(const Ctx& c, const AttnPtrs& P, int b, int g, int ci) {
    const int ql = 8 * c.wid + (c.r32 >> 2), rh = c.r32 & 3, qpos = 64 * ci + ql, hb = 4 * g + rh;
    const int qw0 = 64 * ci + 8 * c.wid;
    const bf16* QB = P.qkv + 3 * QKV_BIG + ((size_t)(b * 8 + hb) * SEQ) * 64;
    const bf16* KS = P.qkv + 4 * QKV_BIG + 2 * QKV_SMALL + ((size_t)(b * 2 + g) * SEQ) * 64; const bf16* VS = KS + QKV_SMALL; const bf16* KW = KS + 2 * QKV_SMALL; const bf16* VW = KS + 3 * QKV_SMALL;
    const bf16* KC = P.kcmp + (size_t)(b * 2 + g) * 512 * 64; const bf16* VC = P.vcmp + (size_t)(b * 2 + g) * 512 * 64;
    bf16x8 qr[4];
#pragma unroll
    for (int d0 = 0; d0 < 4; ++d0) qr[d0] = *(const bf16x8*)(QB + (size_t)qpos * 64 + d0 * 16 + c.hi * 8);
    const float* gp = P.gates + ((size_t)b * SEQ + qpos) * 24 + hb * 3; float g0 = gp[0], g1 = gp[1], g2 = gp[2];
    asm volatile("" : "+v"(qr[0]), "+v"(qr[1]), "+v"(qr[2]), "+v"(qr[3]), "+v"(g0), "+v"(g1), "+v"(g2));
    LAS float* lutall = (LAS float*)(c.lds + LDS_LUT);
    if (threadIdx.x < 460) { const int hh = threadIdx.x / 115, d = threadIdx.x % 115; lutall[hh * 128 + d] = (d == 114) ? -INFINITY : (P.rel_bias[t5_bucket(d) * 16 + 8 + 4 * g + hh] - P.rel_bias[31 * 16 + 8 + 4 * g + hh]) * LOG2E; }
    const LAS float* lut = lutall + rh * 128;
    LAS float* imp = (LAS float*)(c.lds + LDS_IMP);
    LAS unsigned* selm = (LAS unsigned*)(c.lds + LDS_SELM);
    f32x16 o[2]; float l_reg; float fr[16];
    LAS float* park = (LAS float*)(c.lds + LDS_OST) + c.wid * 1024 + c.lane;
    LAS float* park1 = (LAS float*)(c.lds + LDS_IMP) + c.wid * 1024 + c.lane;
    const int nct = (4 * ci + 3 + 63) >> 6;
    const int nlim = (qpos >= 31) ? ((qpos - 31) >> 4) : -1;
    l_reg = 0.f;
    run_stream<false>(c, KC, VC, 0, nct,
        [&](int t, lds_cptr kp, f32x16& s0, f32x16& s1) { qk_tile(s0, s1, kp, qr); },
        [&](int t, lds_cptr vp, f32x16& s0, f32x16& s1) { hook_cmp(s0, s1, nlim - 64 * t - 4 * c.hi, 0.f); l_reg += rowsum32(s0, s1); });
    const float Lc = pair_sum(l_reg); const float cbn = Lc > 0.f ? -__builtin_amdgcn_logf(Lc) : -INFINITY;
    o[0] = f32x16{}; o[1] = f32x16{};
    {
        float carry = 0.f;
        run_stream<true>(c, KC, VC, 0, nct,
          [&](int t, lds_cptr kp, f32x16& s0, f32x16& s1) { qk_tile(s0, s1, kp, qr); },
          [&](int t, lds_cptr vp, f32x16& s0, f32x16& s1) {
            hook_cmp(s0, s1, nlim - 64 * t - 4 * c.hi, cbn);
#pragma unroll
            for (int half = 0; half < 2; ++half) {
                float g4[4], e[4];
#pragma unroll
                for (int a = 0; a < 4; ++a) { const float x0 = half ? s1[4 * a] : s0[4 * a], x1 = half ? s1[4 * a + 1] : s0[4 * a + 1], x2 = half ? s1[4 * a + 2] : s0[4 * a + 2], x3 = half ? s1[4 * a + 3] : s0[4 * a + 3];
                    float gs = (x0 + x1) + (x2 + x3), es = x3;
                    gs += __shfl_xor(gs, 1); gs += __shfl_xor(gs, 2); es += __shfl_xor(es, 1); es += __shfl_xor(es, 2);
                    g4[a] = gs; e[a] = es; }
                float x[4];
#pragma unroll
                for (int a = 0; a < 4; ++a) { auto rr = __builtin_amdgcn_permlane32_swap(__float_as_uint(e[a]), __float_as_uint(e[a]), false, false); x[a] = __uint_as_float(c.hi ? rr[0] : rr[1]); }
                const int jb = 16 * t + 8 * half;
                float iv[4];
                if (c.hi) {
#pragma unroll
                    for (int a = 0; a < 4; ++a) iv[a] = g4[a] + x[a]; }
                else { iv[0] = g4[0] + carry; iv[1] = g4[1] + x[0]; iv[2] = g4[2] + x[1]; iv[3] = g4[3] + x[2]; carry = x[3]; }
                if (rh == 0) {
#pragma unroll
                    for (int a = 0; a < 4; ++a) imp[ql * 128 + jb + 2 * a + c.hi] = iv[a]; }
            }
            pv_tile<false>(o, vp, s0, s1, 0u);
        });
    }
    {
        asm volatile("s_waitcnt lgkmcnt(0)\n\ts_barrier" ::: "memory");
        const int qq = 8 * c.wid + (c.lane >> 3), cc = c.lane & 7;
        unsigned m0 = 0u, m1 = 0u, m2w = 0u, m3 = 0u;
        if (ci <= 15) { m0 = (ci == 31) ? 0xffffffffu : ((2u << ci) - 1u); }
        else {
            float v[16];
#pragma unroll
            for (int k = 0; k < 16; ++k) { const int j = cc + 8 * k; v[k] = (j >= 1 && j <= ci - 2) ? imp[qq * 128 + j] : -INFINITY; }
            for (int it = 0; it < 13; ++it) {
                float m = v[0]; int jb = cc;
#pragma unroll
                for (int k = 1; k < 16; ++k) if (v[k] > m) { m = v[k]; jb = cc + 8 * k; }
#pragma unroll
                for (int sft = 1; sft < 8; sft <<= 1) { const float mo = __shfl_xor(m, sft); const int jo = __shfl_xor(jb, sft); if (mo > m || (mo == m && jo < jb)) { m = mo; jb = jo; } }
                if (m > -INFINITY) { const unsigned bit = 1u << (jb & 31); const int wsel = jb >> 5;
                    m0 |= (wsel == 0) ? bit : 0u; m1 |= (wsel == 1) ? bit : 0u; m2w |= (wsel == 2) ? bit : 0u; m3 |= (wsel == 3) ? bit : 0u;
#pragma unroll
                    for (int k = 0; k < 16; ++k) if (cc + 8 * k == jb) v[k] = -INFINITY; }
            }
            m0 |= 1u;
#pragma unroll
            for (int z = 0; z < 2; ++z) { const int jf = ci - z; const unsigned bit = 1u << (jf & 31); const int wsel = jf >> 5;
                m0 |= (wsel == 0) ? bit : 0u; m1 |= (wsel == 1) ? bit : 0u; m2w |= (wsel == 2) ? bit : 0u; m3 |= (wsel == 3) ? bit : 0u; }
        }
        if (cc == 0) { selm[qq * 4 + 0] = m0; selm[qq * 4 + 1] = m1; selm[qq * 4 + 2] = m2w; selm[qq * 4 + 3] = m3; }
        asm volatile("s_waitcnt lgkmcnt(0)\n\ts_barrier" ::: "memory");
    }
    row_factors(c, g0, fr);
#pragma unroll
    for (int r = 0; r < 16; ++r) { park[r * 64] = o[0][r] * fr[r]; park1[r * 64] = o[1][r] * fr[r]; }
    {
        const unsigned w0 = selm[ql * 4 + 0], w1 = selm[ql * 4 + 1], w2 = selm[ql * 4 + 2], w3 = selm[ql * 4 + 3];
        o[0] = f32x16{}; o[1] = f32x16{}; l_reg = 0.f;
        auto sel_pred = [&](int t) -> bool { const unsigned wsel = (t < 32) ? w0 : (t < 64) ? w1 : (t < 96) ? w2 : w3; return (wsel >> (t & 31)) & 1u; };
        auto sel_one = [&](int t, lds_cptr kp, lds_cptr vp) { const bool pred = sel_pred(t); if (!__any(pred)) return; const int key0 = 64 * t;
            f32x16 s0, s1; qk_tile(s0, s1, kp, qr);
            if (qw0 - key0 - 63 >= 113) { hook_exp(s0, s1); const float rs = rowsum32(s0, s1); l_reg += pred ? rs : 0.f;
                if (__all(pred)) pv_tile<false>(o, vp, s0, s1, 0u); else pv_tile<true>(o, vp, s0, s1, pred ? 0xffffffffu : 0u); }
            else { hook_general(s0, s1, qpos - key0 - 4 * c.hi, 1 << 30, lut, pred); l_reg += rowsum32(s0, s1); pv_tile<false>(o, vp, s0, s1, 0u); } };
        run_stream_pairs(c, KS, VS, 0, ci + 1, sel_one,
            [&](int t, lds_cptr kpA, lds_cptr vpA, lds_cptr kpB, lds_cptr vpB) {
                if (qw0 - 64 * (t + 1) - 63 >= 113) {
                    const bool pa = sel_pred(t), pb = sel_pred(t + 1);
                    f32x16 a0, a1, b0, b1; qk_tile(a0, a1, kpA, qr); qk_tile(b0, b1, kpB, qr);
                    hook_exp(a0, a1); hook_exp(b0, b1);
                    const float ra = rowsum32(a0, a1), rb = rowsum32(b0, b1); l_reg += (pa ? ra : 0.f) + (pb ? rb : 0.f);
                    pv_tile<true>(o, vpA, a0, a1, pa ? 0xffffffffu : 0u); pv_tile<true>(o, vpB, b0, b1, pb ? 0xffffffffu : 0u);
                } else { sel_one(t, kpA, vpA); sel_one(t + 1, kpB, vpB); } });
        const float Ls = pair_sum(l_reg);
        row_factors(c, g1 / Ls, fr);
#pragma unroll
        for (int r = 0; r < 16; ++r) { park[r * 64] += o[0][r] * fr[r]; park1[r * 64] += o[1][r] * fr[r]; }
    }
    {
        o[0] = f32x16{}; o[1] = f32x16{}; l_reg = 0.f;
        run_stream<true>(c, KW, VW, ci >= 8 ? ci - 8 : 0, ci + 1,
            [&](int t, lds_cptr kp, f32x16& s0, f32x16& s1) { qk_tile(s0, s1, kp, qr); },
            [&](int t, lds_cptr vp, f32x16& s0, f32x16& s1) { const int key0 = 64 * t;
                if (qw0 - key0 - 63 >= 113 && qw0 + 7 - key0 < 512) hook_exp(s0, s1); else hook_general(s0, s1, qpos - key0 - 4 * c.hi, 512, lut, true);
                l_reg += rowsum32(s0, s1);
                pv_tile<false>(o, vp, s0, s1, 0u); });
        const float Lw = pair_sum(l_reg);
        row_factors(c, g2 / Lw, fr);
#pragma unroll
        for (int r = 0; r < 16; ++r) { o[0][r] = park[r * 64] + o[0][r] * fr[r]; o[1][r] = park1[r * 64] + o[1][r] * fr[r]; }
        asm volatile("s_waitcnt lgkmcnt(0)" ::: "memory");
    }
    bf16* dst = P.mix + ((size_t)b * SEQ + 64 * ci + 8 * c.wid) * DM + 512 + g * 256;
    store_rows(c, o, dst, [](int row) { return (size_t)(row >> 2) * DM + (row & 3) * 64; });
    asm volatile("s_waitcnt lgkmcnt(0)\n\ts_barrier" ::: "memory");
}

__device__ __forceinline__ void attn_phase(LAS unsigned char* lds, const AttnPtrs& P, unsigned* qcounter) {
    Ctx c = make_ctx(lds, threadIdx.x);
    LAS unsigned* misc = (LAS unsigned*)(c.lds + LDS_MISC);
    for (;;) {
        if (threadIdx.x == 0) misc[0] = __hip_atomic_fetch_add(qcounter, 1u, __ATOMIC_RELAXED, __HIP_MEMORY_SCOPE_AGENT);
        asm volatile("s_waitcnt vmcnt(0) lgkmcnt(0)\n\ts_barrier" ::: "memory");
        const unsigned k = misc[0];
        asm volatile("s_waitcnt lgkmcnt(0)\n\ts_barrier" ::: "memory");
        if (k >= 2016u) break;
        if (k < 512u) { const int s_ = 127 - (int)(k >> 3), bg = k & 7; nsa_item(c, P, bg >> 1, bg & 1, s_); }
        else if (k < 1504u) { const int kk = (int)k - 512, j = kk >> 5, bh = kk & 31; moba_past_item(c, P, bh >> 3, bh & 7, j); }
        else { const int kk = (int)k - 1504; const int s_ = 63 - (kk >> 3), bg = kk & 7; nsa_item(c, P, bg >> 1, bg & 1, s_); }
    }
}
__device__ __forceinline__ void moba_merge_phase(LAS unsigned char* lds, const AttnPtrs& P, int vcu, int G) {
    Ctx c = make_ctx(lds, threadIdx.x);
    for (int k = vcu; k < 1024; k += G) moba_own_item(c, P, k >> 8, (k >> 5) & 7, k & 31);
}
#undef MFMA32
#undef ATT_WAIT_BAR
}
namespace cmpr {
using bf16x8 = __attribute__((ext_vector_type(8))) short;
using f32x16 = __attribute__((ext_vector_type(16))) float;
constexpr int HID_PITCH = 528;
__device__ __forceinline__ float gelu_tanh(float v) { const float u = fminf(fmaxf(0.7978845608028654f * (v + 0.044715f * v * v * v), -15.f), 15.f); const float e = __expf(2.f * u); return 0.5f * v * (1.f + (e - 1.f) / (e + 1.f)); }
__device__ __forceinline__ void compress_unit(LAS unsigned char* lds, int unit, const bf16* qkv, const bf16* w1k, const bf16* w1v, const bf16* w2k, const bf16* w2v, const float* cbp, const float* kncmp, bf16* kcmp, bf16* vcmp) {
    const int tid = threadIdx.x, lane = tid & 63, r32 = lane & 31, hi = lane >> 5; const int wid = __builtin_amdgcn_readfirstlane(tid >> 6);
    const int kv = unit & 1, u = (unit >> 1) & 15, bg = unit >> 5;
    const bf16* src = qkv + 4 * QKV_BIG + (kv ? QKV_SMALL : 0) + (size_t)bg * SEQ * 64;
    const bf16* w1 = kv ? w1v : w1k; const bf16* w2 = kv ? w2v : w2k;
    const int n0 = 32 * u;
    { const bf16* sp = src + (size_t)16 * n0 * 64;
      for (int ch = tid; ch < 4224; ch += NTHREADS) { v4u v = {0u, 0u, 0u, 0u}; if (16 * n0 + (ch >> 3) < SEQ) v = *(const GAS v4u*)(sp + (size_t)ch * 8);
          *(LAS v4u*)(lds + ((ch ^ ((ch >> 7) & 15)) << 4)) = v; } }
    asm volatile("s_waitcnt vmcnt(0) lgkmcnt(0)\n\ts_barrier" ::: "memory");
    const bf16* bp = w1 + ((size_t)wid * 64 + lane) * 8;
    f32x16 acc = {};
#pragma unroll 8
    for (int kk = 0; kk < 128; ++kk) { const int lc = r32 * 128 + 2 * kk + hi; const bf16x8 a = *(const LAS bf16x8*)(lds + ((lc ^ ((lc >> 7) & 15)) << 4)), bfr = *(const bf16x8*)(bp + (size_t)kk * 4096); acc = __builtin_amdgcn_mfma_f32_32x32x16_bf16(a, bfr, acc, 0, 0, 0); }
    float cb = 0.f;
#pragma unroll 8
    for (int ic = 0; ic < 32; ++ic) cb += cbp[(ic * 2 + kv) * 256 + 32 * wid + r32];
    LAS unsigned char* hidL = lds + 69632;
#pragma unroll
    for (int r = 0; r < 16; ++r) { const int n = (r & 3) + 8 * (r >> 2) + 4 * hi; *(LAS bf16*)(hidL + n * HID_PITCH + (32 * wid + r32) * 2) = (bf16)f2bf(gelu_tanh(acc[r] + cb)); }
    asm volatile("s_waitcnt lgkmcnt(0)\n\ts_barrier" ::: "memory");
    if (wid == 0) {
        f32x16 o0 = {}, o1 = {};
#pragma unroll 4
        for (int kk = 0; kk < 16; ++kk) { const bf16x8 hb = *(const LAS bf16x8*)(hidL + r32 * HID_PITCH + (16 * kk + 8 * hi) * 2);
            const bf16x8 a0 = *(const bf16x8*)(w2 + (size_t)r32 * 256 + 16 * kk + 8 * hi), a1 = *(const bf16x8*)(w2 + (size_t)(32 + r32) * 256 + 16 * kk + 8 * hi);
            o0 = __builtin_amdgcn_mfma_f32_32x32x16_bf16(a0, hb, o0, 0, 0, 0); o1 = __builtin_amdgcn_mfma_f32_32x32x16_bf16(a1, hb, o1, 0, 0, 0); }
        float rs = 1.f;
        if (!kv) { float ss = 0.f;
#pragma unroll
            for (int r = 0; r < 16; ++r) ss += o0[r] * o0[r] + o1[r] * o1[r];
            auto rr = __builtin_amdgcn_permlane32_swap(__float_as_uint(ss), __float_as_uint(ss), false, false); ss = __uint_as_float(rr[0]) + __uint_as_float(rr[1]);
            rs = rsqrtf(ss * (1.f / 64.f) + 1e-6f); }
        const int n = n0 + r32; bf16* dst = (kv ? vcmp : kcmp) + ((size_t)bg * 512 + n) * 64;
#pragma unroll
        for (int r = 0; r < 16; ++r) { const int d = (r & 3) + 8 * (r >> 2) + 4 * hi;
            float v0 = o0[r] * rs, v1 = o1[r] * rs; if (!kv) { v0 *= kncmp[d]; v1 *= kncmp[d + 32]; }
            if (n >= NCMP) { v0 = 0.f; v1 = 0.f; }
            dst[d] = (bf16)f2bf(v0); dst[d + 32] = (bf16)f2bf(v1); }
    }
    asm volatile("s_waitcnt lgkmcnt(0)\n\ts_barrier" ::: "memory");
}
}
__global__ void __launch_bounds__(NTHREADS, 2) mk_fwd(Args a) {
    extern __shared__ __attribute__((aligned(16))) unsigned char lds[];
    Frame F;
    F.lds = (LAS unsigned char*)lds;
    F.tid = threadIdx.x; F.lane = F.tid & 63; F.wave = __builtin_amdgcn_readfirstlane(F.tid >> 6);
    F.G = gridDim.x; { const int bx = blockIdx.x; F.vcu = (F.G % 8 == 0) ? (bx % 8) * (F.G / 8) + bx / 8 : bx; }
    cg::grid_group grid = cg::this_grid();
    volatile LAS unsigned* xst = (volatile LAS unsigned*)(F.lds + 147424);
    if (F.tid < 8) xst[F.tid] = 0u;
    __syncthreads();
    const XcdBarrier xbar = xcd_barrier_post((unsigned*)(a.ws + WS_CTL) + 4096, xst);
    unsigned char* ws = a.ws;
    const int lo = a.ph_lo, hi = a.ph_hi;
    const att::AttnPtrs P{(const bf16*)(ws + WS_QKV), (const float*)(ws + WS_KMP), (const float*)(ws + WS_GATES), (const bf16*)(ws + WS_KCMP), (const bf16*)(ws + WS_VCMP), a.in[2], (bf16*)(ws + WS_MIX),
                          (unsigned*)(ws + WS_SELG), (bf16*)(ws + WS_PARTO), (float*)(ws + WS_PARTL)};
#define IN(k) (lo <= (k) && (k) < hi)
#define SEAM(k) do { if (IN(k) && IN((k) + 1)) { if ((k) == 0) grid.sync(); else xcd_barrier(xbar); } } while (0)
    if (IN(0)) { phase_prologue_a(F, a); } SEAM(0);
    if (IN(1)) { phase_prologue_b(F, a); } SEAM(1);
    if (IN(2)) {
        pg8::Gemm g{(const pg8::bf16_t*)(ws + WS_H), (const pg8::bf16_t*)(ws + WS_WIN), TOK, NIN_PAD, DM}; pg8::StaticOrder S; S.init(TOK, NIN_PAD, F.G, (int)blockIdx.x);
        pg8::EpiInProj E{(pg8::bf16_t*)(ws + WS_QKV), (float*)(ws + WS_GATES), (float*)(ws + WS_KMP), a.in[7], a.in[8], a.in[9], a.in[11], a.in[12]};
        pg8::gemm_phase<pg8::EpiInProj, pg8::StaticOrder, true, true>(F.lds, g, S, E);
    } SEAM(2);
    if (IN(3)) {
        att::moba_gate_phase(P, F.vcu, F.G, F.tid);
        for (int unit = F.vcu; unit < 256; unit += F.G)
            cmpr::compress_unit(F.lds, unit, (const bf16*)(ws + WS_QKV), (const bf16*)(ws + WS_W1K), (const bf16*)(ws + WS_W1V), (const bf16*)(ws + WS_W2K), (const bf16*)(ws + WS_W2V),
                                (const float*)(ws + WS_CBP), a.in[10], (bf16*)(ws + WS_KCMP), (bf16*)(ws + WS_VCMP));
    } SEAM(3);
    if (IN(4)) {
                att::attn_phase(F.lds, P, (unsigned*)(ws + WS_CTL) + 64);
    } SEAM(4);
    if (IN(5)) { att::moba_merge_phase(F.lds, P, F.vcu, F.G); } SEAM(5);
    if (IN(6)) {
        pg8::Gemm g{(const pg8::bf16_t*)(ws + WS_MIX), (const pg8::bf16_t*)(ws + WS_WOUT), TOK, DM, DM}; pg8::StaticOrder S; S.init(TOK, DM, F.G, (int)blockIdx.x);
        pg8::EpiOutProj E{a.in[0], a.out, (const float*)(ws + WS_MOD) + 2 * DM};
        pg8::gemm_phase<pg8::EpiOutProj, pg8::StaticOrder, true, true>(F.lds, g, S, E);
    } SEAM(6);
    if (IN(7)) { phase_norm2(F, a); } SEAM(7);
    if (IN(8)) {
        pg8::Gemm g{(const pg8::bf16_t*)(ws + WS_H), (const pg8::bf16_t*)(ws + WS_WGU), TOK, 2 * FF, DM}; pg8::StaticOrder S; S.init(TOK, 2 * FF, F.G, (int)blockIdx.x);
        pg8::EpiGateUp E{(pg8::bf16_t*)(ws + WS_ACT)};
        pg8::gemm_phase<pg8::EpiGateUp, pg8::StaticOrder, true, true>(F.lds, g, S, E);
    } SEAM(8);
    if (IN(9)) {
        pg8::Gemm g{(const pg8::bf16_t*)(ws + WS_ACT), (const pg8::bf16_t*)(ws + WS_WDN), TOK, DM, FF}; pg8::StaticOrder S; S.init(TOK, DM, F.G, (int)blockIdx.x);
        pg8::EpiDown E{a.out, (const float*)(ws + WS_MOD) + 5 * DM};
        pg8::gemm_phase<pg8::EpiDown, pg8::StaticOrder, true, true>(F.lds, g, S, E);
    }
#undef IN
#undef SEAM
}

static void launch_phases(const Args& base, int lo, int hi, int grid, hipStream_t stream) {
    Args a = base; a.ph_lo = lo; a.ph_hi = hi;
    if (hi - lo > 1) { void* args[] = {&a}; (void)hipLaunchCooperativeKernel((const void*)mk_fwd, dim3(grid), dim3(NTHREADS), args, LDS_BYTES, stream); }
    else hipLaunchKernelGGL(mk_fwd, dim3(grid), dim3(NTHREADS), LDS_BYTES, stream, a);
}
extern "C" void kernel_launch(void* const* d_in, const int* in_sizes, int n_in, void* d_out, int out_size, void* d_ws, size_t ws_size, hipStream_t stream) {
    static int grid = 0;
    if (grid == 0) {
        int dev = 0, cus = 0, per_cu = 0;
        if (n_in != 23 || ws_size < 452 * MiB || hipGetDevice(&dev) != hipSuccess || hipDeviceGetAttribute(&cus, hipDeviceAttributeMultiprocessorCount, dev) != hipSuccess) { grid = -1; return; }
        if (hipFuncSetAttribute((const void*)mk_fwd, hipFuncAttributeMaxDynamicSharedMemorySize, LDS_BYTES) != hipSuccess) { grid = -1; return; }
        if (hipOccupancyMaxActiveBlocksPerMultiprocessor(&per_cu, (const void*)mk_fwd, NTHREADS, LDS_BYTES) != hipSuccess || per_cu < 1) { grid = -1; return; }
        grid = cus;
    }
    if (grid < 0) return;
    (void)hipMemsetAsync((char*)d_ws + WS_CTL, 0, CTL_ZERO_BYTES, stream);
    Args a{};
    for (int i = 0; i < 23; ++i) a.in[i] = (const float*)d_in[i];
    a.out = (float*)d_out; a.ws = (unsigned char*)d_ws;
    unsigned char* ws = (unsigned char*)d_ws;
#if HYBRID == 1
    launch_phases(a, 0, 1, grid, stream); launch_phases(a, 1, 2, grid, stream); launch_phases(a, 2, 3, grid, stream);
    const bf16* qkv = (const bf16*)(ws + WS_QKV); bf16* mix = (bf16*)(ws + WS_MIX); bf16* kcmp = (bf16*)(ws + WS_KCMP); bf16* vcmp = (bf16*)(ws + WS_VCMP);
    int* sel = (int*)(ws + 344 * MiB); float* obuf = (float*)(ws + 348 * MiB); const float* gates = (const float*)(ws + WS_GATES);
    nq::k_compress<<<dim3(4 * 2 * 512, 2), 256, 0, stream>>>(qkv, a.in[13], a.in[14], a.in[15], a.in[16], a.in[17], a.in[18], a.in[10], kcmp, vcmp);
    nq::k_moba<<<4 * 8 * SEQ / 4, 256, 0, stream>>>(qkv, (const float*)(ws + WS_KMP), a.in[2], mix);
    nq::k_nsa_cmp<<<4 * 2 * SEQ, 256, 0, stream>>>(qkv, kcmp, vcmp, gates, obuf, sel);
    nq::k_nsa_sel<<<4 * 2 * SEQ, 256, 0, stream>>>(qkv, sel, a.in[2], gates, obuf);
    nq::k_nsa_win<<<4 * 2 * SEQ, 256, 0, stream>>>(qkv, a.in[2], gates, obuf, mix);
    launch_phases(a, 5, 6, grid, stream); launch_phases(a, 6, 7, grid, stream); launch_phases(a, 7, 8, grid, stream); launch_phases(a, 8, 9, grid, stream);
#elif HYBRID == 2
    launch_phases(a, 0, 1, grid, stream); launch_phases(a, 1, 2, grid, stream); launch_phases(a, 2, 3, grid, stream);
    nq::k_compress<<<dim3(4 * 2 * 512, 2), 256, 0, stream>>>((const bf16*)(ws + WS_QKV), a.in[13], a.in[14], a.in[15], a.in[16], a.in[17], a.in[18], a.in[10], (bf16*)(ws + WS_KCMP), (bf16*)(ws + WS_VCMP));
    launch_phases(a, 4, 5, grid, stream);
    launch_phases(a, 5, 6, grid, stream); launch_phases(a, 6, 7, grid, stream); launch_phases(a, 7, 8, grid, stream); launch_phases(a, 8, 9, grid, stream);
#elif HYBRID == 3
    for (int p = 0; p < N_PHASES; ++p) { launch_phases(a, p, p + 1, grid, stream);
#if defined(ABL_REPS)
        if (p == 3) { static bool once = false; if (!once) { once = true; (void)hipFuncSetAttribute((const void*)k_attn_abl, hipFuncAttributeMaxDynamicSharedMemorySize, LDS_BYTES); }
            for (int r = 0; r < ABL_REPS; ++r) { (void)hipMemsetAsync((char*)d_ws + WS_CTL + 512, 0, 4, stream); hipLaunchKernelGGL(k_attn_abl, dim3(grid), dim3(NTHREADS), LDS_BYTES, stream, a); } }
#endif
#if defined(TIME_PHASE)
        if (p == TIME_PHASE) { for (int r = 0; r < TIME_REPS; ++r) { (void)hipMemsetAsync((char*)d_ws + WS_CTL, 0, CTL_ZERO_BYTES, stream); launch_phases(a, p, p + 1, grid, stream); } }
#endif
    }
#else
    launch_phases(a, 0, N_PHASES, grid, stream);
#endif
}
```

Baseline: 1.680 ms.

## Swizzle K tiles in LDS, move MoBA own-block into work queue, interleave sel pairs

```diff
diff --git a/kernel.hip b/kernel.hip
--- a/kernel.hip
+++ b/kernel.hip
@@ -300,8 +300,8 @@
 constexpr size_t WS_ACT = WS_QKV;
 constexpr size_t WS_END = 344 * MiB;
 constexpr size_t WS_PARTO = 344 * MiB;
-constexpr size_t WS_PARTL = 444 * MiB;
-constexpr size_t WS_SELG = 448 * MiB;
+constexpr size_t WS_PARTL = 472 * MiB;
+constexpr size_t WS_SELG = 476 * MiB;
 constexpr size_t QKV_BIG = (size_t)4 * 8 * SEQ * 64, QKV_SMALL = (size_t)4 * 2 * SEQ * 64;
 constexpr int RING_BYTES = 131072, LDS_BYTES = 147456;
 constexpr int N_PHASES = 10;
@@ -321,7 +321,7 @@
     for (int o = 1; o < 64; o <<= 1) v += __shfl_xor(v, o);
     return v;
 }
-struct Args { const float* in[23]; float* out; unsigned char* ws; int ph_lo, ph_hi; };
+struct Args { const float* in[23]; float* out; unsigned char* ws; int ph_lo, ph_hi, flags, pad; };
 struct Frame { LAS unsigned char* lds; int tid, lane, wave, vcu, G; };
 
 struct MapId { __device__ __forceinline__ size_t off(int n, int k, int K) const { return (size_t)n * K + k; } };
@@ -513,6 +513,9 @@
 #ifndef ATT_STAGGER
 #define ATT_STAGGER 0
 #endif
+#ifndef ATT_SLEEP
+#define ATT_SLEEP 24
+#endif
 namespace ATT_NS {
 using bf16x8 = __attribute__((ext_vector_type(8))) short;
 using s16x4 = __attribute__((ext_vector_type(4))) short;
@@ -545,9 +548,9 @@
 __device__ __forceinline__ void run_stream(const Ctx& c, const bf16* Kb, const bf16* Vb, int t0, int t1, QK&& qk, SM&& sm) {
     const int n = t1 - t0; if (n <= 0) return;
     const int lane = fresh_lane(), r32 = lane & 31, hi = lane >> 5; const unsigned lds0 = (unsigned)(uintptr_t)c.lds;
-    const bf16* ks = Kb + (lane * 64 + c.wid * 8); const bf16* vs = Vb + ((16 * (c.wid & 3) + (lane >> 2)) * 64 + (c.wid >> 2) * 32 + (lane & 3) * 8);
+    const bf16* ks = Kb + ((8 * c.wid + (lane >> 3)) * 64 + (((lane & 7) ^ (((8 * c.wid + (lane >> 3)) >> 1) & 7)) << 3)); const bf16* vs = Vb + ((16 * (c.wid & 3) + (lane >> 2)) * 64 + (c.wid >> 2) * 32 + (lane & 3) * 8);
     const unsigned kdst = lds0 + c.wid * 1024, vdst = lds0 + 8192 + c.wid * 1024;
-    const lds_cptr kp0 = (lds_cptr)c.lds + hi * 1024 + r32 * 16;
+    const lds_cptr kp0 = (lds_cptr)c.lds + r32 * 128;
     const lds_cptr vp0 = (lds_cptr)c.lds + 8192 + ((lane >> 4) & 1) * 32 + (lane & 3) * 8 + (4 * hi + ((lane & 15) >> 2)) * 64;
 #define ATT_ISSUE(t, so) do { if (ATT_ABL & 4) break; glds16(ks + (size_t)(t) * 4096, (unsigned)__builtin_amdgcn_readfirstlane(kdst + (so))); if (HASV) glds16(vs + (size_t)(t) * 4096, (unsigned)__builtin_amdgcn_readfirstlane(vdst + (so))); } while (0)
     ATT_ISSUE(t0, 0); if (n > 1) ATT_ISSUE(t0 + 1, SLOT);
@@ -578,9 +581,9 @@
 __device__ __forceinline__ void run_stream_pairs(const Ctx& c, const bf16* Kb, const bf16* Vb, int t0, int t1, FN1&& fn1, FN2&& fn2) {
     const int n = t1 - t0; if (n <= 0) return;
     const int lane = fresh_lane(), r32 = lane & 31, hi = lane >> 5; const unsigned lds0 = (unsigned)(uintptr_t)c.lds;
-    const bf16* ks = Kb + (lane * 64 + c.wid * 8); const bf16* vs = Vb + ((16 * (c.wid & 3) + (lane >> 2)) * 64 + (c.wid >> 2) * 32 + (lane & 3) * 8);
+    const bf16* ks = Kb + ((8 * c.wid + (lane >> 3)) * 64 + (((lane & 7) ^ (((8 * c.wid + (lane >> 3)) >> 1) & 7)) << 3)); const bf16* vs = Vb + ((16 * (c.wid & 3) + (lane >> 2)) * 64 + (c.wid >> 2) * 32 + (lane & 3) * 8);
     const unsigned kdst = lds0 + c.wid * 1024, vdst = lds0 + 8192 + c.wid * 1024;
-    const lds_cptr kp0 = (lds_cptr)c.lds + hi * 1024 + r32 * 16;
+    const lds_cptr kp0 = (lds_cptr)c.lds + r32 * 128;
     const lds_cptr vp0 = (lds_cptr)c.lds + 8192 + ((lane >> 4) & 1) * 32 + (lane & 3) * 8 + (4 * hi + ((lane & 15) >> 2)) * 64;
 #define ATT_ISSUE1(t, so) do { glds16(ks + (size_t)(t) * 4096, (unsigned)__builtin_amdgcn_readfirstlane(kdst + (so))); glds16(vs + (size_t)(t) * 4096, (unsigned)__builtin_amdgcn_readfirstlane(vdst + (so))); } while (0)
     ATT_ISSUE1(t0, 0); if (n > 1) ATT_ISSUE1(t0 + 1, SLOT);
@@ -597,8 +600,9 @@
 }
 __device__ __forceinline__ void qk_tile(f32x16& s0, f32x16& s1, lds_cptr kp, const bf16x8 (&qr)[4]) {
     bf16x8 kf[8];
-#pragma unroll
-    for (int d0 = 0; d0 < 4; ++d0) { kf[2 * d0] = *(const LAS bf16x8*)(kp + d0 * 2048); kf[2 * d0 + 1] = *(const LAS bf16x8*)(kp + d0 * 2048 + 512); }
+    { const int l = fresh_lane(), f = ((l & 31) >> 1) & 7, hi = l >> 5;
+#pragma unroll
+      for (int d0 = 0; d0 < 4; ++d0) { const int off = ((2 * d0 + hi) ^ f) << 4; kf[2 * d0] = *(const LAS bf16x8*)(kp + off); kf[2 * d0 + 1] = *(const LAS bf16x8*)(kp + 4096 + off); } }
     const f32x16 z = {};
     s0 = MFMA32(kf[0], qr[0], z); s1 = MFMA32(kf[1], qr[0], z);
 #pragma unroll
@@ -621,6 +625,34 @@
     o[0] = MFMA32(__builtin_bit_cast(bf16x8, pw3), ATT_VFR(3), o[0]); o[1] = MFMA32(__builtin_bit_cast(bf16x8, pw3), ATT_VFR(7), o[1]);
 #undef ATT_VFR
 }
+#define ATT_SB() __builtin_amdgcn_sched_barrier(0)
+struct KF { bf16x8 f[8]; };
+struct VF { s16x4 lo[8], hi[8]; };
+struct PW4 { u32x4 w0, w1, w2, w3; };
+__device__ __forceinline__ void ld_k(KF& k, lds_cptr kp) {
+    const int l = fresh_lane(), f = ((l & 31) >> 1) & 7, hi = l >> 5;
+#pragma unroll
+    for (int d0 = 0; d0 < 4; ++d0) { const int off = ((2 * d0 + hi) ^ f) << 4; k.f[2 * d0] = *(const LAS bf16x8*)(kp + off); k.f[2 * d0 + 1] = *(const LAS bf16x8*)(kp + 4096 + off); } }
+__device__ __forceinline__ void qk_mfma(f32x16& s0, f32x16& s1, const KF& k, const bf16x8 (&qr)[4]) {
+    const f32x16 z = {};
+    s0 = MFMA32(k.f[0], qr[0], z); s1 = MFMA32(k.f[1], qr[0], z);
+#pragma unroll
+    for (int d0 = 1; d0 < 4; ++d0) { s0 = MFMA32(k.f[2 * d0], qr[d0], s0); s1 = MFMA32(k.f[2 * d0 + 1], qr[d0], s1); } }
+__device__ __forceinline__ void ld_v(VF& v, lds_cptr vp) {
+#pragma unroll
+    for (int i = 0; i < 8; ++i) { v.lo[i] = vtr(vp + ((i >> 2) * 4096 + (i & 3) * 1024)); v.hi[i] = vtr(vp + ((i >> 2) * 4096 + (i & 3) * 1024 + 512)); } }
+__device__ __forceinline__ PW4 pack4(const f32x16& p0, const f32x16& p1, unsigned mask) { PW4 w;
+    w.w0 = (u32x4){cvtpk(p0[0], p0[1]), cvtpk(p0[2], p0[3]), cvtpk(p0[4], p0[5]), cvtpk(p0[6], p0[7])}; w.w1 = (u32x4){cvtpk(p0[8], p0[9]), cvtpk(p0[10], p0[11]), cvtpk(p0[12], p0[13]), cvtpk(p0[14], p0[15])};
+    w.w2 = (u32x4){cvtpk(p1[0], p1[1]), cvtpk(p1[2], p1[3]), cvtpk(p1[4], p1[5]), cvtpk(p1[6], p1[7])}; w.w3 = (u32x4){cvtpk(p1[8], p1[9]), cvtpk(p1[10], p1[11]), cvtpk(p1[12], p1[13]), cvtpk(p1[14], p1[15])};
+    w.w0 &= mask; w.w1 &= mask; w.w2 &= mask; w.w3 &= mask; return w; }
+__device__ __forceinline__ void pv_mfma(f32x16 (&o)[2], const VF& v, const PW4& w) {
+#define ATT_VF(i) (bf16x8){v.lo[i][0], v.lo[i][1], v.lo[i][2], v.lo[i][3], v.hi[i][0], v.hi[i][1], v.hi[i][2], v.hi[i][3]}
+    o[0] = MFMA32(__builtin_bit_cast(bf16x8, w.w0), ATT_VF(0), o[0]); o[1] = MFMA32(__builtin_bit_cast(bf16x8, w.w0), ATT_VF(4), o[1]);
+    o[0] = MFMA32(__builtin_bit_cast(bf16x8, w.w1), ATT_VF(1), o[0]); o[1] = MFMA32(__builtin_bit_cast(bf16x8, w.w1), ATT_VF(5), o[1]);
+    o[0] = MFMA32(__builtin_bit_cast(bf16x8, w.w2), ATT_VF(2), o[0]); o[1] = MFMA32(__builtin_bit_cast(bf16x8, w.w2), ATT_VF(6), o[1]);
+    o[0] = MFMA32(__builtin_bit_cast(bf16x8, w.w3), ATT_VF(3), o[0]); o[1] = MFMA32(__builtin_bit_cast(bf16x8, w.w3), ATT_VF(7), o[1]);
+#undef ATT_VF
+}
 __device__ __forceinline__ float rowsum32(const f32x16& p0, const f32x16& p1) { if (ATT_ABL & 32) return p0[0]; float a = p0[0] + p1[0], b = p0[1] + p1[1];
 #pragma unroll
     for (int r = 2; r < 16; r += 2) { a += p0[r]; asm volatile("" : "+v"(a)); b += p0[r + 1]; asm volatile("" : "+v"(b)); a += p1[r]; asm volatile("" : "+v"(a)); b += p1[r + 1]; asm volatile("" : "+v"(b)); }
@@ -629,13 +661,16 @@
     if (ATT_ABL & 16) return;
 #pragma unroll
     for (int r = 0; r < 16; ++r) { s0[r] = __builtin_amdgcn_exp2f(s0[r]); s1[r] = __builtin_amdgcn_exp2f(s1[r]); } }
-__device__ __forceinline__ void hook_general(f32x16& s0, f32x16& s1, int base, int win, const LAS float* lut, bool pred) {
-    const int inval = 114;
+__device__ __forceinline__ void hook_near(f32x16& s0, f32x16& s1, int base, const LAS float* lut) {
     asm volatile("" : "+v"(base));
 #pragma unroll
     for (int r = 0; r < 16; ++r) { const int d0 = base - ((r & 3) + 8 * (r >> 2)), d1 = d0 - 32;
-        const int i0 = (pred && (unsigned)d0 < (unsigned)win) ? min(d0, 113) : inval, i1 = (pred && (unsigned)d1 < (unsigned)win) ? min(d1, 113) : inval;
-        s0[r] = __builtin_amdgcn_exp2f(s0[r] + lut[i0]); s1[r] = __builtin_amdgcn_exp2f(s1[r] + lut[i1]); } }
+        s0[r] = __builtin_amdgcn_exp2f(s0[r] + lut[min(max(d0, -1), 113) + 1]); s1[r] = __builtin_amdgcn_exp2f(s1[r] + lut[min(max(d1, -1), 113) + 1]); } }
+__device__ __forceinline__ void hook_edge(f32x16& s0, f32x16& s1, int base, int win) {
+    asm volatile("" : "+v"(base));
+#pragma unroll
+    for (int r = 0; r < 16; ++r) { const int d0 = base - ((r & 3) + 8 * (r >> 2)), d1 = d0 - 32;
+        s0[r] = __builtin_amdgcn_exp2f(d0 < win ? s0[r] : -INFINITY); s1[r] = __builtin_amdgcn_exp2f(d1 < win ? s1[r] : -INFINITY); } }
 __device__ __forceinline__ void hook_cmp(f32x16& s0, f32x16& s1, int nrel  , float cb) {
     asm volatile("" : "+v"(nrel));
 #pragma unroll
@@ -710,7 +745,7 @@
 }
 __device__ __forceinline__ void moba_lut(const Ctx& c, const AttnPtrs& P, int h) {
     LAS float* lut = (LAS float*)(c.lds + LDS_LUT);
-    if (threadIdx.x < 115) lut[threadIdx.x] = (threadIdx.x == 114) ? -INFINITY : (P.rel_bias[t5_bucket(threadIdx.x) * 16 + h] - P.rel_bias[31 * 16 + h]) * LOG2E;
+    if (threadIdx.x < 115) lut[threadIdx.x] = (threadIdx.x == 0) ? -INFINITY : (P.rel_bias[t5_bucket(threadIdx.x - 1) * 16 + h] - P.rel_bias[31 * 16 + h]) * LOG2E;
 }
 __device__ __forceinline__ void moba_past_item(const Ctx& c, const AttnPtrs& P, int b, int h, int j) {
     const int bh = b * 8 + h, tid = threadIdx.x;
@@ -718,13 +753,14 @@
     moba_lut(c, P, h);
     const LAS float* lut = (const LAS float*)(c.lds + LDS_LUT);
     { const int lane = fresh_lane(); const unsigned lds0 = (unsigned)(uintptr_t)c.lds;
-      const bf16* ks = KA + (lane * 64 + c.wid * 8); const bf16* vs = VA + ((16 * (c.wid & 3) + (lane >> 2)) * 64 + (c.wid >> 2) * 32 + (lane & 3) * 8);
+      const bf16* ks = KA + ((8 * c.wid + (lane >> 3)) * 64 + (((lane & 7) ^ (((8 * c.wid + (lane >> 3)) >> 1) & 7)) << 3)); const bf16* vs = VA + ((16 * (c.wid & 3) + (lane >> 2)) * 64 + (c.wid >> 2) * 32 + (lane & 3) * 8);
 #pragma unroll
       for (int tt = 0; tt < 4; ++tt) { glds16(ks + tt * 4096, (unsigned)__builtin_amdgcn_readfirstlane(lds0 + c.wid * 1024 + tt * SLOT)); glds16(vs + tt * 4096, (unsigned)__builtin_amdgcn_readfirstlane(lds0 + 8192 + c.wid * 1024 + tt * SLOT)); } }
     LAS unsigned short* list = (LAS unsigned short*)(c.lds + LDS_IMP);
     LAS unsigned* wcnt = (LAS unsigned*)(c.lds + LDS_MISC) + 8;
     const unsigned* sg = P.selg + (size_t)bh * SEQ;
-    int total = 0;
+    if (tid < 256) list[tid] = (unsigned short)((256 * j + tid) | (3 << 13));
+    int total = 256;
     for (int base = (j + 1) * 256; base < SEQ; base += 512) {
         const int q = base + tid; const unsigned m = (q < SEQ) ? sg[q] : 0u; const bool sel = (m >> j) & 1u;
         const unsigned long long bal = __ballot(sel);
@@ -743,22 +779,22 @@
     asm volatile("s_waitcnt vmcnt(0) lgkmcnt(0)\n\ts_barrier" ::: "memory");
     for (int ch = c.wid; ch < nchunks; ch += 8) {
         const int lane = fresh_lane(), r32 = lane & 31, hi = lane >> 5;
-        const lds_cptr kp0 = (lds_cptr)c.lds + hi * 1024 + r32 * 16;
+        const lds_cptr kp0 = (lds_cptr)c.lds + r32 * 128;
         const lds_cptr vp0 = (lds_cptr)c.lds + 8192 + ((lane >> 4) & 1) * 32 + (lane & 3) * 8 + (4 * hi + ((lane & 15) >> 2)) * 64;
         const unsigned e = list[32 * ch + r32]; const bool valid = e != 0xFFFFu; const int q = valid ? (int)(e & 0x1FFFu) : SEQ - 1;
         bf16x8 qr[4];
 #pragma unroll
         for (int d0 = 0; d0 < 4; ++d0) qr[d0] = *(const bf16x8*)(QA + (size_t)q * 64 + d0 * 16 + hi * 8);
         asm volatile("" : "+v"(qr[0]), "+v"(qr[1]), "+v"(qr[2]), "+v"(qr[3]));
-        const bool anynear = __any(valid && (q >> 8) == j + 1);
+        const bool anynear = __any(valid && (unsigned)((q >> 8) - j) <= 1u);
         f32x16 o[2]; o[0] = f32x16{}; o[1] = f32x16{}; float l_reg = 0.f;
 #pragma unroll 1
         for (int tt = 0; tt < 4; ++tt) { f32x16 s0, s1; qk_tile(s0, s1, kp0 + tt * SLOT, qr);
-            if (anynear) hook_general(s0, s1, q - (256 * j + 64 * tt) - 4 * hi, 1 << 30, lut, true); else hook_exp(s0, s1);
+            if (anynear) hook_near(s0, s1, q - (256 * j + 64 * tt) - 4 * hi, lut); else hook_exp(s0, s1);
             l_reg += rowsum32(s0, s1);
             pv_tile<false>(o, vp0 + tt * SLOT, s0, s1, 0u); }
         const float L = pair_sum(l_reg);
-        if (hi == 0 && valid) P.part_l[((size_t)bh * SEQ + q) * 3 + (e >> 13)] = L;
+        if (hi == 0 && valid) P.part_l[((size_t)bh * SEQ + q) * 4 + (e >> 13)] = L;
         LAS bf16* stg = (LAS bf16*)(c.lds + LDS_OST) + c.wid * 2048;
 #pragma unroll
         for (int r = 0; r < 16; ++r) { const int orow = (r & 3) + 8 * (r >> 2) + 4 * hi;
@@ -768,51 +804,29 @@
 #pragma unroll
         for (int it = 0; it < 4; ++it) { const int row = it * 8 + (lane >> 3), chn = lane & 7; const unsigned e2 = list[32 * ch + row];
             const u32x4 v = *(const LAS u32x4*)(stg + row * 64 + chn * 8);
-            if (e2 != 0xFFFFu) *(u32x4*)(P.part_o + (((size_t)bh * SEQ + (e2 & 0x1FFFu)) * 3 + (e2 >> 13)) * 64 + chn * 8) = v; }
+            if (e2 != 0xFFFFu) *(u32x4*)(P.part_o + (((size_t)bh * SEQ + (e2 & 0x1FFFu)) * 4 + (e2 >> 13)) * 64 + chn * 8) = v; }
         asm volatile("s_waitcnt lgkmcnt(0)" ::: "memory");
     }
     asm volatile("s_waitcnt lgkmcnt(0)\n\ts_barrier" ::: "memory");
 }
-__device__ __forceinline__ void moba_own_item(const Ctx& c, const AttnPtrs& P, int b, int h, int i) {
-    const int bh = b * 8 + h; const int q0 = 256 * i + 32 * c.wid, qpos = q0 + c.r32;
-    const bf16* QA = P.qkv + ((size_t)bh * SEQ) * 64; const bf16* KA = QA + QKV_BIG; const bf16* VA = QA + 2 * QKV_BIG;
-    bf16x8 qr[4];
-#pragma unroll
-    for (int d0 = 0; d0 < 4; ++d0) qr[d0] = *(const bf16x8*)(QA + (size_t)qpos * 64 + d0 * 16 + c.hi * 8);
-    asm volatile("" : "+v"(qr[0]), "+v"(qr[1]), "+v"(qr[2]), "+v"(qr[3]));
-    moba_lut(c, P, h);
-    const LAS float* lut = (const LAS float*)(c.lds + LDS_LUT);
-    asm volatile("s_waitcnt lgkmcnt(0)\n\ts_barrier" ::: "memory");
-    f32x16 o[2]; o[0] = f32x16{}; o[1] = f32x16{}; float l_reg = 0.f;
-    run_stream<true>(c, KA, VA, 4 * i, 4 * i + 4,
-        [&](int t, lds_cptr kp, f32x16& s0, f32x16& s1) { if (q0 + 31 - 64 * t < 0) return; qk_tile(s0, s1, kp, qr); },
-        [&](int t, lds_cptr vp, f32x16& s0, f32x16& s1) { const int key0 = 64 * t; if (q0 + 31 - key0 < 0) return;
-            hook_general(s0, s1, qpos - key0 - 4 * c.hi, 1 << 30, lut, true); l_reg += rowsum32(s0, s1); pv_tile<false>(o, vp, s0, s1, 0u); });
-    const float Lown = pair_sum(l_reg);
-    const int lane = fresh_lane(), r32 = lane & 31, hi = lane >> 5;
-    LAS float* stgf = (LAS float*)c.lds + c.wid * 2048;
-    LAS float* wsf = (LAS float*)(c.lds + LDS_WSF) + c.wid * 64;
-#pragma unroll
-    for (int r = 0; r < 16; ++r) { const int orow = (r & 3) + 8 * (r >> 2) + 4 * hi;
-#pragma unroll
-        for (int d0 = 0; d0 < 2; ++d0) stgf[orow * 64 + d0 * 32 + r32] = o[d0][r]; }
-    if (hi == 0) wsf[r32] = Lown;
-    asm volatile("s_waitcnt lgkmcnt(0)" ::: "memory");
-#pragma unroll
-    for (int it = 0; it < 4; ++it) { const int row = it * 8 + (lane >> 3), chn = lane & 7; const int q = 256 * i + 32 * c.wid + row;
-        const size_t qi = (size_t)bh * SEQ + q; const int ns = __popc(P.selg[qi]);
-        float Lt = wsf[row]; f32x4 a0 = *(const LAS f32x4*)(stgf + row * 64 + chn * 8), a1 = *(const LAS f32x4*)(stgf + row * 64 + chn * 8 + 4);
-#pragma unroll
-        for (int sidx = 0; sidx < 3; ++sidx) if (sidx < ns) { Lt += P.part_l[qi * 3 + sidx]; const u32x4 pv = *(const u32x4*)(P.part_o + (qi * 3 + sidx) * 64 + chn * 8);
+__device__ __forceinline__ void moba_merge_pass(const AttnPtrs& P, int vcu, int G, int tid) {
+    const int lane = tid & 63, h = lane >> 3, chn = lane & 7; const int wid = __builtin_amdgcn_readfirstlane(tid >> 6);
+#pragma unroll 2
+    for (int tok = vcu * 8 + wid; tok < TOK; tok += G * 8) { const int b = tok >> 13, q = tok & (SEQ - 1);
+        const size_t qi = (size_t)(b * 8 + h) * SEQ + q; const int ns = __popc(P.selg[qi]);
+        float Lt = P.part_l[qi * 4 + 3]; const u32x4 pw = *(const u32x4*)(P.part_o + (qi * 4 + 3) * 64 + chn * 8);
+        f32x4 a0 = {__uint_as_float(pw.x << 16), __uint_as_float(pw.x & 0xffff0000u), __uint_as_float(pw.y << 16), __uint_as_float(pw.y & 0xffff0000u)};
+        f32x4 a1 = {__uint_as_float(pw.z << 16), __uint_as_float(pw.z & 0xffff0000u), __uint_as_float(pw.w << 16), __uint_as_float(pw.w & 0xffff0000u)};
+#pragma unroll
+        for (int sidx = 0; sidx < 3; ++sidx) if (sidx < ns) { Lt += P.part_l[qi * 4 + sidx]; const u32x4 pv = *(const u32x4*)(P.part_o + (qi * 4 + sidx) * 64 + chn * 8);
             a0 += (f32x4){__uint_as_float(pv.x << 16), __uint_as_float(pv.x & 0xffff0000u), __uint_as_float(pv.y << 16), __uint_as_float(pv.y & 0xffff0000u)};
             a1 += (f32x4){__uint_as_float(pv.z << 16), __uint_as_float(pv.z & 0xffff0000u), __uint_as_float(pv.w << 16), __uint_as_float(pv.w & 0xffff0000u)}; }
         const float inv = 1.f / Lt; a0 *= inv; a1 *= inv;
         const u32x4 w = {cvtpk(a0[0], a0[1]), cvtpk(a0[2], a0[3]), cvtpk(a1[0], a1[1]), cvtpk(a1[2], a1[3])};
-        *(u32x4*)(P.mix + ((size_t)b * SEQ + q) * DM + h * 64 + chn * 8) = w; }
-    asm volatile("s_waitcnt lgkmcnt(0)\n\ts_barrier" ::: "memory");
-}
-
-__device__ __forceinline__ void nsa_item(const Ctx& c, const AttnPtrs& P, int b, int g, int ci) {
+        *(u32x4*)(P.mix + (size_t)tok * DM + h * 64 + chn * 8) = w; }
+}
+
+__device__ __forceinline__ void nsa_item(const Ctx& c, const AttnPtrs& P, int b, int g, int ci, int flags = 0) {
     const int ql = 8 * c.wid + (c.r32 >> 2), rh = c.r32 & 3, qpos = 64 * ci + ql, hb = 4 * g + rh;
     const int qw0 = 64 * ci + 8 * c.wid;
     const bf16* QB = P.qkv + 3 * QKV_BIG + ((size_t)(b * 8 + hb) * SEQ) * 64;
@@ -824,7 +838,7 @@
     const float* gp = P.gates + ((size_t)b * SEQ + qpos) * 24 + hb * 3; float g0 = gp[0], g1 = gp[1], g2 = gp[2];
     asm volatile("" : "+v"(qr[0]), "+v"(qr[1]), "+v"(qr[2]), "+v"(qr[3]), "+v"(g0), "+v"(g1), "+v"(g2));
     LAS float* lutall = (LAS float*)(c.lds + LDS_LUT);
-    if (threadIdx.x < 460) { const int hh = threadIdx.x / 115, d = threadIdx.x % 115; lutall[hh * 128 + d] = (d == 114) ? -INFINITY : (P.rel_bias[t5_bucket(d) * 16 + 8 + 4 * g + hh] - P.rel_bias[31 * 16 + 8 + 4 * g + hh]) * LOG2E; }
+    if (threadIdx.x < 460) { const int hh = threadIdx.x / 115, d = threadIdx.x % 115; lutall[hh * 128 + d] = (d == 0) ? -INFINITY : (P.rel_bias[t5_bucket(d - 1) * 16 + 8 + 4 * g + hh] - P.rel_bias[31 * 16 + 8 + 4 * g + hh]) * LOG2E; }
     const LAS float* lut = lutall + rh * 128;
     LAS float* imp = (LAS float*)(c.lds + LDS_IMP);
     LAS unsigned* selm = (LAS unsigned*)(c.lds + LDS_SELM);
@@ -834,14 +848,14 @@
     const int nct = (4 * ci + 3 + 63) >> 6;
     const int nlim = (qpos >= 31) ? ((qpos - 31) >> 4) : -1;
     l_reg = 0.f;
-    run_stream<false>(c, KC, VC, 0, nct,
+    if (!(flags & 16)) run_stream<false>(c, KC, VC, 0, nct,
         [&](int t, lds_cptr kp, f32x16& s0, f32x16& s1) { qk_tile(s0, s1, kp, qr); },
         [&](int t, lds_cptr vp, f32x16& s0, f32x16& s1) { hook_cmp(s0, s1, nlim - 64 * t - 4 * c.hi, 0.f); l_reg += rowsum32(s0, s1); });
     const float Lc = pair_sum(l_reg); const float cbn = Lc > 0.f ? -__builtin_amdgcn_logf(Lc) : -INFINITY;
     o[0] = f32x16{}; o[1] = f32x16{};
     {
         float carry = 0.f;
-        run_stream<true>(c, KC, VC, 0, nct,
+        if (!(flags & 32)) run_stream<true>(c, KC, VC, 0, nct,
           [&](int t, lds_cptr kp, f32x16& s0, f32x16& s1) { qk_tile(s0, s1, kp, qr); },
           [&](int t, lds_cptr vp, f32x16& s0, f32x16& s1) {
             hook_cmp(s0, s1, nlim - 64 * t - 4 * c.hi, cbn);
@@ -908,15 +922,25 @@
             f32x16 s0, s1; qk_tile(s0, s1, kp, qr);
             if (qw0 - key0 - 63 >= 113) { hook_exp(s0, s1); const float rs = rowsum32(s0, s1); l_reg += pred ? rs : 0.f;
                 if (__all(pred)) pv_tile<false>(o, vp, s0, s1, 0u); else pv_tile<true>(o, vp, s0, s1, pred ? 0xffffffffu : 0u); }
-            else { hook_general(s0, s1, qpos - key0 - 4 * c.hi, 1 << 30, lut, pred); l_reg += rowsum32(s0, s1); pv_tile<false>(o, vp, s0, s1, 0u); } };
-        run_stream_pairs(c, KS, VS, 0, ci + 1, sel_one,
+            else { hook_near(s0, s1, qpos - key0 - 4 * c.hi, lut); const float rs = rowsum32(s0, s1); l_reg += pred ? rs : 0.f;
+                if (__all(pred)) pv_tile<false>(o, vp, s0, s1, 0u); else pv_tile<true>(o, vp, s0, s1, pred ? 0xffffffffu : 0u); } };
+        if (!(flags & 4)) run_stream_pairs(c, KS, VS, 0, ci + 1, sel_one,
             [&](int t, lds_cptr kpA, lds_cptr vpA, lds_cptr kpB, lds_cptr vpB) {
                 if (qw0 - 64 * (t + 1) - 63 >= 113) {
                     const bool pa = sel_pred(t), pb = sel_pred(t + 1);
-                    f32x16 a0, a1, b0, b1; qk_tile(a0, a1, kpA, qr); qk_tile(b0, b1, kpB, qr);
-                    hook_exp(a0, a1); hook_exp(b0, b1);
-                    const float ra = rowsum32(a0, a1), rb = rowsum32(b0, b1); l_reg += (pa ? ra : 0.f) + (pb ? rb : 0.f);
-                    pv_tile<true>(o, vpA, a0, a1, pa ? 0xffffffffu : 0u); pv_tile<true>(o, vpB, b0, b1, pb ? 0xffffffffu : 0u);
+                    const bool xa = __any(pa), xb = __any(pb);
+                    if (!xa && !xb) return;
+                    if (!xb) { sel_one(t, kpA, vpA); return; }
+                    if (!xa) { sel_one(t + 1, kpB, vpB); return; }
+                    KF kA, kB; ld_k(kA, kpA); ATT_SB();
+                    f32x16 a0, a1, b0, b1; qk_mfma(a0, a1, kA, qr); ATT_SB();
+                    VF vA, vB; ld_k(kB, kpB); ld_v(vA, vpA); ATT_SB();
+                    qk_mfma(b0, b1, kB, qr); hook_exp(a0, a1);
+                    const float ra = rowsum32(a0, a1); const PW4 wa = pack4(a0, a1, pa ? 0xffffffffu : 0u); ATT_SB();
+                    ld_v(vB, vpB); ATT_SB();
+                    pv_mfma(o, vA, wa); hook_exp(b0, b1);
+                    const float rb = rowsum32(b0, b1); const PW4 wb = pack4(b0, b1, pb ? 0xffffffffu : 0u); l_reg += (pa ? ra : 0.f) + (pb ? rb : 0.f); ATT_SB();
+                    pv_mfma(o, vB, wb);
                 } else { sel_one(t, kpA, vpA); sel_one(t + 1, kpB, vpB); } });
         const float Ls = pair_sum(l_reg);
         row_factors(c, g1 / Ls, fr);
@@ -925,10 +949,10 @@
     }
     {
         o[0] = f32x16{}; o[1] = f32x16{}; l_reg = 0.f;
-        run_stream<true>(c, KW, VW, ci >= 8 ? ci - 8 : 0, ci + 1,
+        if (!(flags & 8)) run_stream<true>(c, KW, VW, ci >= 8 ? ci - 8 : 0, ci + 1,
             [&](int t, lds_cptr kp, f32x16& s0, f32x16& s1) { qk_tile(s0, s1, kp, qr); },
             [&](int t, lds_cptr vp, f32x16& s0, f32x16& s1) { const int key0 = 64 * t;
-                if (qw0 - key0 - 63 >= 113 && qw0 + 7 - key0 < 512) hook_exp(s0, s1); else hook_general(s0, s1, qpos - key0 - 4 * c.hi, 512, lut, true);
+                if (qw0 - key0 - 63 < 113) hook_near(s0, s1, qpos - key0 - 4 * c.hi, lut); else if (qw0 + 7 - key0 >= 512) hook_edge(s0, s1, qpos - key0 - 4 * c.hi, 512); else hook_exp(s0, s1);
                 l_reg += rowsum32(s0, s1);
                 pv_tile<false>(o, vp, s0, s1, 0u); });
         const float Lw = pair_sum(l_reg);
@@ -942,7 +966,7 @@
     asm volatile("s_waitcnt lgkmcnt(0)\n\ts_barrier" ::: "memory");
 }
 
-__device__ __forceinline__ void attn_phase(LAS unsigned char* lds, const AttnPtrs& P, unsigned* qcounter) {
+__device__ __forceinline__ void attn_phase(LAS unsigned char* lds, const AttnPtrs& P, unsigned* qcounter, int flags) {
     Ctx c = make_ctx(lds, threadIdx.x);
     LAS unsigned* misc = (LAS unsigned*)(c.lds + LDS_MISC);
     for (;;) {
@@ -950,15 +974,13 @@
         asm volatile("s_waitcnt vmcnt(0) lgkmcnt(0)\n\ts_barrier" ::: "memory");
         const unsigned k = misc[0];
         asm volatile("s_waitcnt lgkmcnt(0)\n\ts_barrier" ::: "memory");
-        if (k >= 2016u) break;
-        if (k < 512u) { const int s_ = 127 - (int)(k >> 3), bg = k & 7; nsa_item(c, P, bg >> 1, bg & 1, s_); }
-        else if (k < 1504u) { const int kk = (int)k - 512, j = kk >> 5, bh = kk & 31; moba_past_item(c, P, bh >> 3, bh & 7, j); }
-        else { const int kk = (int)k - 1504; const int s_ = 63 - (kk >> 3), bg = kk & 7; nsa_item(c, P, bg >> 1, bg & 1, s_); }
-    }
-}
-__device__ __forceinline__ void moba_merge_phase(LAS unsigned char* lds, const AttnPtrs& P, int vcu, int G) {
-    Ctx c = make_ctx(lds, threadIdx.x);
-    for (int k = vcu; k < 1024; k += G) moba_own_item(c, P, k >> 8, (k >> 5) & 7, k & 31);
+        if (k >= 2048u) break;
+        const bool is_mp = k >= 512u && k < 1536u;
+        if (flags & (is_mp ? 2 : 1)) continue;
+        if (k < 512u) { const int s_ = 127 - (int)(k >> 3), bg = k & 7; nsa_item(c, P, bg >> 1, bg & 1, s_, flags); }
+        else if (k < 1536u) { const int kk = (int)k - 512, j = kk >> 5, bh = kk & 31; moba_past_item(c, P, bh >> 3, bh & 7, j); }
+        else { const int kk = (int)k - 1536; const int s_ = 63 - (kk >> 3), bg = kk & 7; nsa_item(c, P, bg >> 1, bg & 1, s_, flags); }
+    }
 }
 #undef MFMA32
 #undef ATT_WAIT_BAR
@@ -1042,9 +1064,9 @@
                                 (const float*)(ws + WS_CBP), a.in[10], (bf16*)(ws + WS_KCMP), (bf16*)(ws + WS_VCMP));
     } SEAM(3);
     if (IN(4)) {
-                att::attn_phase(F.lds, P, (unsigned*)(ws + WS_CTL) + 64);
+                att::attn_phase(F.lds, P, (unsigned*)(ws + WS_CTL) + 64, a.flags);
     } SEAM(4);
-    if (IN(5)) { att::moba_merge_phase(F.lds, P, F.vcu, F.G); } SEAM(5);
+    if (IN(5)) { att::moba_merge_pass(P, F.vcu, F.G, F.tid); } SEAM(5);
     if (IN(6)) {
         pg8::Gemm g{(const pg8::bf16_t*)(ws + WS_MIX), (const pg8::bf16_t*)(ws + WS_WOUT), TOK, DM, DM}; pg8::StaticOrder S; S.init(TOK, DM, F.G, (int)blockIdx.x);
         pg8::EpiOutProj E{a.in[0], a.out, (const float*)(ws + WS_MOD) + 2 * DM};
@@ -1065,8 +1087,8 @@
 #undef SEAM
 }
 
-static void launch_phases(const Args& base, int lo, int hi, int grid, hipStream_t stream) {
-    Args a = base; a.ph_lo = lo; a.ph_hi = hi;
+static void launch_phases(const Args& base, int lo, int hi, int grid, hipStream_t stream, int flags = 0) {
+    Args a = base; a.ph_lo = lo; a.ph_hi = hi; a.flags = flags;
     if (hi - lo > 1) { void* args[] = {&a}; (void)hipLaunchCooperativeKernel((const void*)mk_fwd, dim3(grid), dim3(NTHREADS), args, LDS_BYTES, stream); }
     else hipLaunchKernelGGL(mk_fwd, dim3(grid), dim3(NTHREADS), LDS_BYTES, stream, a);
 }
@@ -1074,7 +1096,7 @@
     static int grid = 0;
     if (grid == 0) {
         int dev = 0, cus = 0, per_cu = 0;
-        if (n_in != 23 || ws_size < 452 * MiB || hipGetDevice(&dev) != hipSuccess || hipDeviceGetAttribute(&cus, hipDeviceAttributeMultiprocessorCount, dev) != hipSuccess) { grid = -1; return; }
+        if (n_in != 23 || ws_size < 480 * MiB || hipGetDevice(&dev) != hipSuccess || hipDeviceGetAttribute(&cus, hipDeviceAttributeMultiprocessorCount, dev) != hipSuccess) { grid = -1; return; }
         if (hipFuncSetAttribute((const void*)mk_fwd, hipFuncAttributeMaxDynamicSharedMemorySize, LDS_BYTES) != hipSuccess) { grid = -1; return; }
         if (hipOccupancyMaxActiveBlocksPerMultiprocessor(&per_cu, (const void*)mk_fwd, NTHREADS, LDS_BYTES) != hipSuccess || per_cu < 1) { grid = -1; return; }
         grid = cus;
@@ -1101,14 +1123,15 @@
     launch_phases(a, 4, 5, grid, stream);
     launch_phases(a, 5, 6, grid, stream); launch_phases(a, 6, 7, grid, stream); launch_phases(a, 7, 8, grid, stream); launch_phases(a, 8, 9, grid, stream);
 #elif HYBRID == 3
-    for (int p = 0; p < N_PHASES; ++p) { launch_phases(a, p, p + 1, grid, stream);
+    for (int p = 0; p < N_PHASES; ++p) {
+#if defined(TIME_PHASE)
+        if (p == TIME_PHASE) { for (int r = 0; r < TIME_REPS; ++r) { launch_phases(a, p, p + 1, grid, stream, TIME_FLAGS); (void)hipMemsetAsync((char*)d_ws + WS_CTL, 0, CTL_ZERO_BYTES, stream); } }
+#endif
+        launch_phases(a, p, p + 1, grid, stream);
 #if defined(ABL_REPS)
         if (p == 3) { static bool once = false; if (!once) { once = true; (void)hipFuncSetAttribute((const void*)k_attn_abl, hipFuncAttributeMaxDynamicSharedMemorySize, LDS_BYTES); }
             for (int r = 0; r < ABL_REPS; ++r) { (void)hipMemsetAsync((char*)d_ws + WS_CTL + 512, 0, 4, stream); hipLaunchKernelGGL(k_attn_abl, dim3(grid), dim3(NTHREADS), LDS_BYTES, stream, a); } }
 #endif
-#if defined(TIME_PHASE)
-        if (p == TIME_PHASE) { for (int r = 0; r < TIME_REPS; ++r) { (void)hipMemsetAsync((char*)d_ws + WS_CTL, 0, CTL_ZERO_BYTES, stream); launch_phases(a, p, p + 1, grid, stream); } }
-#endif
     }
 #else
     launch_phases(a, 0, N_PHASES, grid, stream);
```

After: 1.668 ms. Within noise of the previous version (-0.7%).
